# Performance work log

Hardware: AMD Instinct MI355X
Metric: run time of the kernel (lower is better)

The kernel has to match this reference:

```python
"""Hybrid decoder trunk: 4 interleaved layers alternating two causal token mixers.

Layer i uses mixer (i mod 2): even layers = widened short gated convolution mixer (LFM2 style),
odd layers = widened dilated sliding-window attention (LongNet mixture of dilations) with QK-norm
and a T5 relative-position bias table shared by all attention layers. Each layer is a single
pre-RMSNorm residual sub-layer whose branch carries a Mamba-style SiLU gate path.

Inputs:  x (BATCH, SEQ, D_MODEL) float32 plus per-layer weights (see setup_inputs).
Output:  (BATCH, SEQ, D_MODEL) residual stream after DEPTH layers.
"""
import math
import jax, jax.numpy as jnp
from jax import lax

D_MODEL = 1024
BATCH = 4
SEQ = 4096
DEPTH = 4

N_MIXERS = 2
CONV_EXPAND = 2
CONV_WIDTH = D_MODEL * CONV_EXPAND
CONV_K = 3
HEAD_DIM = 64
HEADS_PER_GROUP = D_MODEL // HEAD_DIM
DILATED_GROUPS = ((128, 1), (512, 4), (2048, 16))
N_GROUPS = len(DILATED_GROUPS)
ATTN_WIDTH = HEADS_PER_GROUP * HEAD_DIM
QKV_COLS = N_GROUPS * 3 * ATTN_WIDTH
BLOCK = 128
N_BUCKETS = 32
MAX_DISTANCE = 2048
EPS = 1e-6
N_CONV_LAYERS = (DEPTH + 1) // 2
N_ATTN_LAYERS = DEPTH // 2


def rms_norm(x, g):
    xf = x.astype(jnp.float32)
    y = xf * lax.rsqrt(jnp.mean(xf * xf, axis=-1, keepdims=True) + EPS)
    return (y * g.astype(jnp.float32)).astype(x.dtype)


def t5_bucket(dist):
    """Causal T5 bucket of a non-negative token distance (int32)."""
    max_exact = N_BUCKETS // 2
    d = jnp.maximum(dist, 1).astype(jnp.float32)
    large = max_exact + (jnp.log(d / max_exact) / math.log(MAX_DISTANCE / max_exact)
                         * (N_BUCKETS - max_exact)).astype(jnp.int32)
    large = jnp.minimum(large, N_BUCKETS - 1)
    return jnp.where(dist < max_exact, dist, large)


def short_conv_mixer(h, w_in, w_conv, w_out):
    """y = W_out( silu(z) * B * conv3(C * u) ), causal depthwise width-3 conv.
    h: (B,S,D); w_in: (D, 4*E); w_conv: (K, E); w_out: (E, D)."""
    S = h.shape[1]
    proj = h @ w_in
    b_gate, c_gate, u, z = jnp.split(proj, 4, axis=-1)
    v = c_gate * u
    vp = jnp.pad(v, ((0, 0), (CONV_K - 1, 0), (0, 0)))
    conv = sum(w_conv[k] * vp[:, k:k + S] for k in range(CONV_K))
    y = b_gate * conv * jax.nn.silu(z)
    return y @ w_out


def dilated_group_attention(q, k, v, bias_tab, window, dilation):
    """Causal dilated sliding-window attention for one head group.
    Query t attends to keys t - dilation*j, j = 0..window/dilation, gathered by stride:
    the sequence is split into `dilation` residue classes, each a dense sub-sequence on which
    the pattern is a causal local window, evaluated with banded 128-query blocks.
    q,k,v: (B,S,H,Dh); bias_tab: (N_BUCKETS, H).
    Returns out (B,S,H,Dh) and log softmax denominator lse (B,S,H) in float32."""
    B, S, H, Dh = q.shape
    L = S // dilation
    nb = -(-L // BLOCK)
    Lp = nb * BLOCK
    span = window // dilation

    def to_sub(t):
        t = t.reshape(B, L, dilation, H, Dh).transpose(0, 2, 3, 1, 4)
        t = jnp.pad(t, ((0, 0), (0, 0), (0, 0), (0, Lp - L), (0, 0)))
        return t.reshape(B, dilation, H, nb, BLOCK, Dh)

    def band(t):
        prev = jnp.pad(t, ((0, 0), (0, 0), (0, 0), (1, 0), (0, 0), (0, 0)))[:, :, :, :-1]
        return jnp.concatenate([prev, t], axis=4)

    qs = to_sub(q)
    kb = band(to_sub(k))
    vb = band(to_sub(v))
    logits = jnp.einsum('brhnqd,brhnkd->brhnqk', qs, kb).astype(jnp.float32) * (HEAD_DIM ** -0.5)

    a = jnp.arange(BLOCK)[:, None]
    kk = jnp.arange(2 * BLOCK)[None, :]
    step = BLOCK + a - kk
    blk = jnp.arange(nb)[:, None, None]
    key_pos = (blk - 1) * BLOCK + kk[None]
    valid = (step >= 0) & (step <= span) & (key_pos >= 0)
    bucket = t5_bucket(jnp.clip(step, 0, span) * dilation)
    bias = bias_tab.astype(jnp.float32)[bucket].transpose(2, 0, 1)[:, None]

    logits = jnp.where(valid, logits + bias, -jnp.inf)
    lse = jax.nn.logsumexp(logits, axis=-1)
    probs = jnp.exp(logits - lse[..., None])
    out = jnp.einsum('brhnqk,brhnkd->brhnqd', probs.astype(v.dtype), vb)

    out = out.reshape(B, dilation, H, Lp, Dh)[:, :, :, :L]
    out = out.transpose(0, 3, 1, 2, 4).reshape(B, S, H, Dh)
    lse = lse.reshape(B, dilation, H, Lp)[:, :, :, :L]
    lse = lse.transpose(0, 3, 1, 2).reshape(B, S, H)
    return out, lse


def dilated_attention_mixer(h, w_in, q_gain, k_gain, w_out, rel_bias):
    """Single combined projection -> 3 dilation groups (q,k,v each) + SiLU gate path.
    Group outputs of the same head slot are merged weighted by their softmax denominators.
    h: (B,S,D); w_in: (D, QKV_COLS + ATTN_WIDTH); q_gain/k_gain: (G, Dh);
    w_out: (ATTN_WIDTH, D); rel_bias: (N_BUCKETS, G*H)."""
    B, S, _ = h.shape
    proj = h @ w_in
    qkv = proj[..., :QKV_COLS].reshape(B, S, N_GROUPS, 3, HEADS_PER_GROUP, HEAD_DIM)
    z = proj[..., QKV_COLS:]
    outs, lses = [], []
    for g, (window, dilation) in enumerate(DILATED_GROUPS):
        q = rms_norm(qkv[:, :, g, 0], q_gain[g])
        k = rms_norm(qkv[:, :, g, 1], k_gain[g])
        bias_g = rel_bias[:, g * HEADS_PER_GROUP:(g + 1) * HEADS_PER_GROUP]
        o, l = dilated_group_attention(q, k, qkv[:, :, g, 2], bias_g, window, dilation)
        outs.append(o)
        lses.append(l)
    alpha = jax.nn.softmax(jnp.stack(lses, axis=0), axis=0)
    o = jnp.sum(alpha[..., None] * jnp.stack(outs, axis=0).astype(jnp.float32), axis=0)
    y = o.reshape(B, S, ATTN_WIDTH).astype(h.dtype) * jax.nn.silu(z)
    return y @ w_out


def setup_inputs(seed: int = 0) -> dict:
    key = jax.random.key(seed)
    ks = jax.random.split(key, 12)
    f32 = jnp.float32
    nc, na = N_CONV_LAYERS, N_ATTN_LAYERS
    x = jax.random.normal(ks[0], (BATCH, SEQ, D_MODEL), f32)
    conv_norm = 1.0 + 0.1 * jax.random.normal(ks[1], (nc, D_MODEL), f32)
    conv_w_in = jax.random.normal(ks[2], (nc, D_MODEL, 4 * CONV_WIDTH), f32) * D_MODEL ** -0.5
    conv_w = jax.random.normal(ks[3], (nc, CONV_K, CONV_WIDTH), f32) * CONV_K ** -0.5
    conv_w_out = jax.random.normal(ks[4], (nc, CONV_WIDTH, D_MODEL), f32) * CONV_WIDTH ** -0.5
    attn_norm = 1.0 + 0.1 * jax.random.normal(ks[5], (na, D_MODEL), f32)
    attn_w_in = jax.random.normal(ks[6], (na, D_MODEL, QKV_COLS + ATTN_WIDTH), f32) * D_MODEL ** -0.5
    attn_q_gain = 1.0 + 0.1 * jax.random.normal(ks[7], (na, N_GROUPS, HEAD_DIM), f32)
    attn_k_gain = 1.0 + 0.1 * jax.random.normal(ks[8], (na, N_GROUPS, HEAD_DIM), f32)
    attn_w_out = jax.random.normal(ks[9], (na, ATTN_WIDTH, D_MODEL), f32) * ATTN_WIDTH ** -0.5
    rel_bias = 0.5 * jax.random.normal(ks[10], (N_BUCKETS, N_GROUPS * HEADS_PER_GROUP), f32)
    return {"x": x, "conv_norm": conv_norm, "conv_w_in": conv_w_in, "conv_w": conv_w,
            "conv_w_out": conv_w_out, "attn_norm": attn_norm, "attn_w_in": attn_w_in,
            "attn_q_gain": attn_q_gain, "attn_k_gain": attn_k_gain, "attn_w_out": attn_w_out,
            "rel_bias": rel_bias}


def reference(x, conv_norm, conv_w_in, conv_w, conv_w_out, attn_norm, attn_w_in,
              attn_q_gain, attn_k_gain, attn_w_out, rel_bias):
    for i in range(DEPTH):
        j = i // N_MIXERS
        if i % N_MIXERS == 0:
            h = rms_norm(x, conv_norm[j])
            x = x + short_conv_mixer(h, conv_w_in[j], conv_w[j], conv_w_out[j])
        else:
            h = rms_norm(x, attn_norm[j])
            x = x + dilated_attention_mixer(h, attn_w_in[j], attn_q_gain[j], attn_k_gain[j],
                                            attn_w_out[j], rel_bias)
    return x
```

## Files before the change

### kernel.hip

```cpp
#include <hip/hip_runtime.h>
#include <cstdio>
#include <cstdint>
#include <cmath>
#define MK_PER_PHASE 0
#define OPT_C1 1
#define OPT_RES 1
#define OPT_A1 1
#define OPT_A3 1
#define OPT_A2 1
#define FUSE_CONV 1
#define RES_BF16 1
namespace pg8 {
#define PG8_LAS __attribute__((address_space(3)))
typedef unsigned short bf16_t;
typedef short bf16x8 __attribute__((ext_vector_type(8)));
typedef float f32x4 __attribute__((ext_vector_type(4)));
typedef unsigned u32x4 __attribute__((ext_vector_type(4)));
constexpr int BM = 256, BK = 64, HALF = 128, HTB = HALF * BK * 2  , STAGE_BYTES = 8 * HTB, NXCD = 8, WGM = 8;

__host__ __device__ __forceinline__ int lds_byte(int r, int c) { const int st = (r >> 4) * 2 + (c >> 5), rr = r & 15, cc = c & 31, ob = rr * 64 + cc * 2; return st * 1024 + (ob ^ (((ob >> 9) & 1) << 5)); }
__host__ __device__ __forceinline__ void stage_rc(int b, int& R, int& C) { const int st = b / 1024, sb = b % 1024, swz = sb ^ (((sb >> 9) & 1) << 5); R = (st >> 1) * 16 + swz / 64; C = (st & 1) * 32 + (swz % 64) / 2; }
__host__ __device__ __forceinline__ int perm32(int rho) { const int n = rho >> 4, i = rho & 15; return 8 * (i >> 2) + 4 * n + (i & 3); }

struct Unit { int pm, pn; };
struct Gemm { const bf16_t* A; const bf16_t* Bt; int M, N, K; };

struct StaticOrder {
    int nM, nN, nwg, G, c;
    __host__ __device__ void init(int M, int N, int G_, int c_) { nM = M / BM; nN = N / BM; nwg = nM * nN; G = G_; c = c_; }
    __host__ __device__ bool next(int i, Unit& u) const {
        const long L = (long)i * G + c; if (L >= nwg) return false;
        int wgid = (int)L; { const int q = nwg / NXCD, r = nwg % NXCD, xcd = wgid % NXCD, off = wgid / NXCD; wgid = (xcd < r ? xcd * (q + 1) : r * (q + 1) + (xcd - r) * q) + off; }
        const int nig = WGM * nN, gid = wgid / nig, fm = gid * WGM, gsz = (nM - fm) < WGM ? (nM - fm) : WGM;
        u.pm = fm + ((wgid % nig) % gsz); u.pn = (wgid % nig) / gsz; return true;
    }
    __device__ __forceinline__ void a_ready(const Unit&) const {}
    __device__ __forceinline__ void done(const Unit&) const {}
};

__device__ __forceinline__ unsigned cvt_pk_bf16(float lo, float hi) { unsigned r; asm volatile("v_cvt_pk_bf16_f32 %0, %1, %2" : "=v"(r) : "v"(lo), "v"(hi)); return r; }
typedef float f32x2 __attribute__((ext_vector_type(2)));

template <class Epi, class Sched, bool ALIGN_EPI = false, bool SP2 = false>
__device__ __forceinline__ void gemm_phase(PG8_LAS unsigned char* lds, const Gemm g, const Sched& S, const Epi& E) {
    const int tid = threadIdx.x, wid = __builtin_amdgcn_readfirstlane(tid >> 6), lane = tid & 63, wr = wid >> 2, wc = wid & 3, fr = lane & 15, fq = lane >> 4;
    const int K = g.K, nt = K / BK;
    unsigned voffA[2], voffB[2];
#pragma unroll
    for (int i = 0; i < 2; ++i) { int R, C; stage_rc(tid * 16 + i * 8192, R, C); const int Rb = Epi::PERM ? ((R & ~31) + perm32(R & 31)) : R;
        voffA[i] = (unsigned)(R * K + C) * 2u; voffB[i] = (unsigned)(Rb * K + C) * 2u; }
    const size_t kstep = (size_t)(BK * 2);
    const size_t hstep = (size_t)HALF * K * 2;
    const size_t tstep = 2 * hstep;
    const unsigned ldsw = (unsigned)wid * 1024u;
    const int aoff = lds_byte(wr * 64 + fr, fq * 8), boff = lds_byte(wc * 32 + fr, fq * 8);
#define PG8_SA(b, h) (((b) * 2 + (h)) * HTB)
#define PG8_SB(b, h) ((4 + (b) * 2 + (h)) * HTB)
#define PG8_STAGE(bufoff, gbase, voff) do { _Pragma("unroll") for (int _i = 0; _i < 2; ++_i) \
        __builtin_amdgcn_global_load_lds((const unsigned*)((const char*)(gbase) + (voff)[_i]), (PG8_LAS unsigned*)(lds + (bufoff) + ldsw + _i * 8192), 16, 0, 0); } while (0)
#define PG8_LDA(dst, b, h) do { _Pragma("unroll") for (int m = 0; m < 4; ++m) _Pragma("unroll") for (int k = 0; k < 2; ++k) dst[m][k] = *(const PG8_LAS bf16x8*)(lds + PG8_SA(b, h) + aoff + m * 2048 + k * 1024); } while (0)
#define PG8_LDB(dst, b, h) do { _Pragma("unroll") for (int n = 0; n < 2; ++n) _Pragma("unroll") for (int k = 0; k < 2; ++k) dst[n][k] = *(const PG8_LAS bf16x8*)(lds + PG8_SB(b, h) + boff + n * 2048 + k * 1024); } while (0)
#define PG8_MMA(ai, bj, At, Bt) do { __builtin_amdgcn_s_setprio(1); _Pragma("unroll") for (int m = 0; m < 4; ++m) _Pragma("unroll") for (int n = 0; n < 2; ++n) _Pragma("unroll") for (int k = 0; k < 2; ++k) \
        acc[ai][bj][m][n] = __builtin_amdgcn_mfma_f32_16x16x32_bf16(Bt[n][k], At[m][k], acc[ai][bj][m][n], 0, 0, 0); __builtin_amdgcn_s_setprio(0); } while (0)
#define PG8_WAIT_V(n) asm volatile("s_waitcnt vmcnt(" #n ")" ::: "memory")
#define PG8_WAIT_L(n) asm volatile("s_waitcnt lgkmcnt(" #n ")" ::: "memory")
#define PG8_BAR __builtin_amdgcn_s_barrier()
#define PG8_SCHED __builtin_amdgcn_sched_barrier(0)
    Unit cur, nxt; int ui = 0;
    if (!S.next(0, cur)) return;
    f32x4 acc[2][2][4][2];
#pragma unroll
    for (int a = 0; a < 2; ++a)
#pragma unroll
        for (int b = 0; b < 2; ++b)
#pragma unroll
            for (int m = 0; m < 4; ++m)
#pragma unroll
                for (int n = 0; n < 2; ++n) acc[a][b][m][n] = (f32x4){0.f, 0.f, 0.f, 0.f};
    bf16x8 At[4][2], B0[2][2], B1[2][2];
    const char* cA = (const char*)g.A + (size_t)cur.pm * tstep; const char* cB = (const char*)g.Bt + (size_t)cur.pn * tstep;
    S.a_ready(cur);
    if constexpr (SP2) {
        PG8_STAGE(PG8_SB(0, 0), cB, voffB); PG8_STAGE(PG8_SB(0, 1), cB + hstep, voffB); PG8_STAGE(PG8_SA(0, 0), cA, voffA); PG8_STAGE(PG8_SA(0, 1), cA + hstep, voffA);
        E.begin(lds, S, tid);
        if (wr == 1) PG8_BAR;
        PG8_WAIT_V(2); PG8_BAR;
        PG8_STAGE(PG8_SB(1, 0), cB + kstep, voffB); PG8_STAGE(PG8_SA(1, 0), cA + kstep, voffA); PG8_STAGE(PG8_SB(1, 1), cB + hstep + kstep, voffB);
        PG8_WAIT_V(6); PG8_BAR;
    } else {
        PG8_STAGE(PG8_SB(0, 0), cB, voffB); PG8_STAGE(PG8_SA(0, 0), cA, voffA); PG8_STAGE(PG8_SB(0, 1), cB + hstep, voffB); PG8_STAGE(PG8_SA(0, 1), cA + hstep, voffA);
        if (wr == 1) PG8_BAR;
        PG8_WAIT_V(4); PG8_BAR;
        PG8_STAGE(PG8_SB(1, 0), cB + kstep, voffB); PG8_STAGE(PG8_SA(1, 0), cA + kstep, voffA); PG8_STAGE(PG8_SB(1, 1), cB + hstep + kstep, voffB);
        PG8_WAIT_V(6); PG8_BAR;
    }
    for (;;) {
        const bool has_next = S.next(ui + 1, nxt);
        const char* nA = has_next ? (const char*)g.A + (size_t)nxt.pm * tstep : cA; const char* nB = has_next ? (const char*)g.Bt + (size_t)nxt.pn * tstep : cB;
        for (int t = 0; t < nt; t += 2) {
            const bool last = (t == nt - 2);
            const char* a1 = cA + (size_t)(t + 1) * kstep;
            const char* a2 = last ? nA : cA + (size_t)(t + 2) * kstep; const char* b2 = last ? nB : cB + (size_t)(t + 2) * kstep;
            const char* a3 = a2 + kstep; const char* b3 = b2 + kstep;
            if (last && has_next) S.a_ready(nxt);
            if constexpr (SP2) {
            PG8_LDB(B0, 0, 0); PG8_LDB(B1, 0, 1); PG8_SCHED; PG8_LDA(At, 0, 0); PG8_STAGE(PG8_SA(1, 1), a1 + hstep, voffA);
            PG8_WAIT_V(8); PG8_WAIT_L(0); PG8_BAR; PG8_MMA(0, 0, At, B0); PG8_MMA(0, 1, At, B1); PG8_BAR; PG8_SCHED;
            PG8_LDA(At, 0, 1); PG8_STAGE(PG8_SB(0, 0), b2, voffB); PG8_STAGE(PG8_SB(0, 1), b2 + hstep, voffB); PG8_STAGE(PG8_SA(0, 0), a2, voffA);
            PG8_WAIT_V(8); PG8_WAIT_L(0); PG8_BAR; PG8_MMA(1, 0, At, B0); PG8_MMA(1, 1, At, B1); PG8_BAR; PG8_SCHED;
            PG8_LDB(B0, 1, 0); PG8_LDB(B1, 1, 1); PG8_SCHED; PG8_LDA(At, 1, 0); PG8_STAGE(PG8_SA(0, 1), a2 + hstep, voffA);
            PG8_WAIT_V(8); PG8_WAIT_L(0); PG8_BAR; PG8_MMA(0, 0, At, B0); PG8_MMA(0, 1, At, B1); PG8_BAR; PG8_SCHED;
            PG8_LDA(At, 1, 1); PG8_STAGE(PG8_SB(1, 0), b3, voffB); PG8_STAGE(PG8_SB(1, 1), b3 + hstep, voffB); PG8_STAGE(PG8_SA(1, 0), a3, voffA);
            PG8_WAIT_V(8); PG8_WAIT_L(0); PG8_BAR; PG8_MMA(1, 0, At, B0); PG8_MMA(1, 1, At, B1); PG8_BAR; PG8_SCHED;
            } else {
            PG8_LDB(B0, 0, 0); PG8_SCHED; PG8_LDA(At, 0, 0); PG8_STAGE(PG8_SA(1, 1), a1 + hstep, voffA);
            PG8_WAIT_L(8); PG8_BAR; PG8_WAIT_L(0); PG8_MMA(0, 0, At, B0); PG8_BAR; PG8_SCHED;
            PG8_LDB(B1, 0, 1); PG8_STAGE(PG8_SB(0, 0), b2, voffB);
            PG8_BAR; PG8_WAIT_L(0); PG8_MMA(0, 1, At, B1); PG8_BAR;
            PG8_LDA(At, 0, 1); PG8_STAGE(PG8_SA(0, 0), a2, voffA);
            PG8_BAR; PG8_WAIT_L(0); PG8_MMA(1, 0, At, B0); PG8_BAR; PG8_SCHED;
            PG8_STAGE(PG8_SB(0, 1), b2 + hstep, voffB);
            PG8_WAIT_V(6); PG8_BAR; PG8_MMA(1, 1, At, B1); PG8_BAR;
            PG8_LDB(B0, 1, 0); PG8_SCHED; PG8_LDA(At, 1, 0); PG8_STAGE(PG8_SA(0, 1), a2 + hstep, voffA);
            PG8_WAIT_L(8); PG8_BAR; PG8_WAIT_L(0); PG8_MMA(0, 0, At, B0); PG8_BAR; PG8_SCHED;
            PG8_LDB(B1, 1, 1); PG8_STAGE(PG8_SB(1, 0), b3, voffB);
            PG8_BAR; PG8_WAIT_L(0); PG8_MMA(0, 1, At, B1); PG8_BAR;
            PG8_LDA(At, 1, 1); PG8_STAGE(PG8_SA(1, 0), a3, voffA);
            PG8_BAR; PG8_WAIT_L(0); PG8_MMA(1, 0, At, B0); PG8_BAR; PG8_SCHED;
            PG8_STAGE(PG8_SB(1, 1), b3 + hstep, voffB);
            PG8_WAIT_V(6); PG8_BAR; PG8_MMA(1, 1, At, B1); PG8_BAR;
            }
        }
        if constexpr (ALIGN_EPI) { if (wr == 0) PG8_BAR; }
        if constexpr (!Epi::AFTER_DRAIN) { E(acc, cur, wr, wc, fr, fq, ui); S.done(cur); }
        if (!has_next) break;
#pragma unroll
        for (int a = 0; a < 2; ++a)
#pragma unroll
            for (int b = 0; b < 2; ++b)
#pragma unroll
                for (int m = 0; m < 4; ++m)
#pragma unroll
                    for (int n = 0; n < 2; ++n) acc[a][b][m][n] = (f32x4){0.f, 0.f, 0.f, 0.f};
        cur = nxt; cA = nA; cB = nB; ++ui;
        if constexpr (ALIGN_EPI) { if (wr == 1) PG8_BAR; }
    }
    PG8_WAIT_V(0);
    if constexpr (!ALIGN_EPI) { if (wr == 0) PG8_BAR; }
    PG8_BAR;
    if constexpr (Epi::AFTER_DRAIN) { E.fused(acc, cur, wr, wc, fr, fq, lds, wid, lane); S.done(cur); }
#undef PG8_SA
#undef PG8_SB
#undef PG8_STAGE
#undef PG8_LDA
#undef PG8_LDB
#undef PG8_MMA
#undef PG8_WAIT_V
#undef PG8_WAIT_L
#undef PG8_BAR
#undef PG8_SCHED
}
}

constexpr int BATCH = 4, SEQ = 4096, DM = 1024, MROWS = BATCH * SEQ;
constexpr int CE = 2048, CN = 4 * CE;
constexpr int NH = 16, HD = 64, NG = 3, QKVC = 9216, AN = 10240;
constexpr float EPS = 1e-6f, LOG2E = 1.4426950408889634f, QSCALE = 0.125f * LOG2E;
constexpr int NPHASE = 23;

constexpr size_t MiB = 1u << 20;
constexpr size_t WS_CTL = 0, CTL_ZERO_BYTES = 1 * MiB;
constexpr size_t WS_SSQ = 1 * MiB;
constexpr size_t WS_W1 = 2 * MiB, WS_W2 = 34 * MiB, WS_W3 = 42 * MiB, WS_W4 = 82 * MiB;
constexpr size_t WS_LSE = 86 * MiB;
constexpr size_t WS_BIAS = 89 * MiB;
constexpr size_t WS_XB = 90 * MiB;
constexpr size_t WS_CV = 122 * MiB, WS_CG = 186 * MiB;
constexpr size_t WS_QO = 122 * MiB;
constexpr size_t WS_K = 218 * MiB, WS_V = 250 * MiB, WS_Y = WS_K;
constexpr size_t WS_END = 282 * MiB;
constexpr size_t WS_SIDE = 316 * MiB;
constexpr int CW_TMO = 0, CW_BAR = 4096;

#define GAS __attribute__((address_space(1)))
#define LAS __attribute__((address_space(3)))
typedef unsigned short bf16;
typedef unsigned v4u __attribute__((ext_vector_type(4)));
typedef unsigned v2u __attribute__((ext_vector_type(2)));
typedef float f32x4 __attribute__((ext_vector_type(4)));
typedef short bf16x8 __attribute__((ext_vector_type(8)));
typedef GAS unsigned gu32;
#define RLX_AGENT __ATOMIC_RELAXED, __HIP_MEMORY_SCOPE_AGENT
#define LDS_WAIT() asm volatile("s_waitcnt lgkmcnt(0)" ::: "memory")
#define VM_WAIT() asm volatile("s_waitcnt vmcnt(0)" ::: "memory")
__device__ __forceinline__ unsigned f2bf(float f) { unsigned u = __builtin_bit_cast(unsigned, f); return (u + 0x7fffu + ((u >> 16) & 1u)) >> 16; }
typedef float f32x2_t __attribute__((ext_vector_type(2))); typedef __bf16 bf16x2_t __attribute__((ext_vector_type(2)));
__device__ __forceinline__ unsigned pk2(float lo, float hi) { f32x2_t v = {lo, hi}; bf16x2_t b = __builtin_convertvector(v, bf16x2_t); return __builtin_bit_cast(unsigned, b); }
__device__ __forceinline__ float bf2f(unsigned h) { return __builtin_bit_cast(float, h << 16); }
__device__ __forceinline__ float bflo(unsigned w) { return __builtin_bit_cast(float, w << 16); }
__device__ __forceinline__ float bfhi(unsigned w) { return __builtin_bit_cast(float, w & 0xffff0000u); }
__device__ __forceinline__ float sigmoidf_(float z) { return __builtin_amdgcn_rcpf(1.0f + __builtin_amdgcn_exp2f(-z * LOG2E)); }
__device__ __forceinline__ float row_rs(const float* ssq, int row) {
    const f32x4* p = (const f32x4*)(ssq + (size_t)row * 16);
    const f32x4 s = (p[0] + p[1]) + (p[2] + p[3]);
    return 1.0f / sqrtf(((s.x + s.y) + (s.z + s.w)) * (1.0f / DM) + EPS);
}
__device__ __forceinline__ float wave_sum(float v) {
#pragma unroll
    for (int o = 1; o < 64; o <<= 1) v += __shfl_xor(v, o);
    return v;
}
__device__ __forceinline__ int t5_bucket(int d) {
    if (d < 16) return d;
    int b = 15;
    b += (d >= 16); b += (d >= 22); b += (d >= 30); b += (d >= 40); b += (d >= 54); b += (d >= 73); b += (d >= 99); b += (d >= 134);
    b += (d >= 182); b += (d >= 246); b += (d >= 332); b += (d >= 450); b += (d >= 609); b += (d >= 825); b += (d >= 1117); b += (d >= 1513);
    return b;
}

#define XB_TMO      128
#define XB_XCNT(j)  (256  + 64 * (j))
#define XB_XSUB(j)  (1280 + 64 * (j))
#define XB_XGEN(j)  (2304 + 64 * (j))
#define XB_TOP      3328
#define XB_TOPGEN   3392
#define XCD_BAR_WORDS 3456
#define XB_SPIN_CAP (1u << 18)

__device__ __forceinline__ unsigned xb_ld(unsigned* p)              { return __hip_atomic_load(p, __ATOMIC_RELAXED, __HIP_MEMORY_SCOPE_AGENT); }
__device__ __forceinline__ unsigned xb_add(unsigned* p, unsigned v) { return __hip_atomic_fetch_add(p, v, __ATOMIC_RELAXED, __HIP_MEMORY_SCOPE_AGENT); }
__device__ __forceinline__ unsigned xb_xcc_id() { return (unsigned)__builtin_amdgcn_s_getreg((3 << 11) | 20) & 0xFu; }
#define XB_SPIN(cond, bar) do { unsigned _sp = 0; while (cond) { __builtin_amdgcn_s_sleep(1); \
    if ((++_sp & 255u) == 0u) { if (xb_ld(&(bar)[XB_TMO])) break; if (_sp > XB_SPIN_CAP) { atomicAdd(&(bar)[XB_TMO], 1u); break; } } } } while (0)

struct XcdBarrier {
    unsigned* bar; unsigned x;
    volatile LAS unsigned* st;
};

__device__ __forceinline__ XcdBarrier xcd_barrier_post(unsigned* bar, volatile LAS unsigned* st) {
    XcdBarrier b; b.bar = bar; b.x = xb_xcc_id(); b.st = st;
    if (threadIdx.x == 0) (void)xb_add(&bar[XB_XCNT(b.x)], 1u);
    return b;
}
__device__ __forceinline__ void xcd_barrier_complete(unsigned* bar, unsigned x, unsigned& nloc, unsigned& nx) {
    const unsigned G = gridDim.x * gridDim.y * gridDim.z;
    unsigned sum, cnt, mine, sp = 0u;
    for (;;) {
        sum = 0u; cnt = 0u; mine = 0u;
#pragma unroll
        for (unsigned j = 0; j < 16; ++j) { const unsigned c = xb_ld(&bar[XB_XCNT(j)]); sum += c; cnt += (c > 0u) ? 1u : 0u; mine = (j == x) ? c : mine; }
        if (sum == G) break;
        __builtin_amdgcn_s_sleep(1);
        if ((++sp & 255u) == 0u) { if (xb_ld(&bar[XB_TMO])) break; if (sp > XB_SPIN_CAP) { atomicAdd(&bar[XB_TMO], 1u); break; } }
    }
    nloc = mine > 0u ? mine : 1u; nx = cnt > 0u ? cnt : 1u;
}

__device__ __forceinline__ void xcd_barrier(const XcdBarrier& b) {
    asm volatile("s_waitcnt vmcnt(0)" ::: "memory");
    __syncthreads();
    if (threadIdx.x == 0) {
        unsigned* bar = b.bar;
        __builtin_amdgcn_s_waitcnt(0);
        unsigned nloc = b.st[0], nx = b.st[1];
        if (nloc == 0u) { xcd_barrier_complete(bar, b.x, nloc, nx); b.st[0] = nloc; b.st[1] = nx; }
        const unsigned old = xb_add(&bar[XB_XSUB(b.x)], 1u);
        const unsigned gen = old / nloc;
        if (old + 1u == (gen + 1u) * nloc) {
            __builtin_amdgcn_fence(__ATOMIC_RELEASE, "agent");
            asm volatile("s_waitcnt vmcnt(0)" ::: "memory");
            const unsigned og = xb_add(&bar[XB_TOP], 1u);
            const unsigned tg = og / nx;
            if (og + 1u == (tg + 1u) * nx) xb_add(&bar[XB_TOPGEN], 1u);
            else XB_SPIN(xb_ld(&bar[XB_TOPGEN]) == tg, bar);
            __builtin_amdgcn_fence(__ATOMIC_ACQUIRE, "agent");
            xb_add(&bar[XB_XGEN(b.x)], 1u);
            asm volatile("s_waitcnt vmcnt(0)" ::: "memory");
        } else {
            XB_SPIN(xb_ld(&bar[XB_XGEN(b.x)]) == gen, bar);
            __builtin_amdgcn_fence(__ATOMIC_ACQUIRE, "agent");
            asm volatile("s_waitcnt vmcnt(0)" ::: "memory");
        }
    }
    __syncthreads();
}

#ifndef DUP_EPI
#define DUP_EPI 0
#endif
namespace epi {
using pg8::Unit; using pg8::bf16_t;

__device__ __forceinline__ void rows_rs(const float* ssq, int row0  , int fq, float (&rs)[2][4]) {
    f32x4 pp[2][4];
#pragma unroll
    for (int ai = 0; ai < 2; ++ai)
#pragma unroll
        for (int m = 0; m < 4; ++m) pp[ai][m] = *(const f32x4*)(ssq + (size_t)(row0 + ai * 128 + m * 16) * 16 + 4 * fq);
#pragma unroll
    for (int ai = 0; ai < 2; ++ai)
#pragma unroll
        for (int m = 0; m < 4; ++m) { float t = (pp[ai][m][0] + pp[ai][m][1]) + (pp[ai][m][2] + pp[ai][m][3]); t += __shfl_xor(t, 16); t += __shfl_xor(t, 32); rs[ai][m] = __builtin_amdgcn_rsqf(t * (1.0f / DM) + EPS); }
}
struct ConvIn {
    static constexpr bool PERM = false, AFTER_DRAIN = false, DUP = (DUP_EPI != 0);
    const float* ssq; bf16_t* V; bf16_t* G;
    template <class Sched> __device__ __forceinline__ void begin(LAS unsigned char*, const Sched&, int) const {}
    __device__ __forceinline__ void operator()(const f32x4 (&acc)[2][2][4][2], const Unit& u, int wr, int wc, int fr, int fq, int) const {
        const int ch0 = u.pn * 64 + wc * 16 + 4 * fq;
        float rsv[2][4]; rows_rs(ssq, u.pm * 256 + wr * 64 + fr, fq, rsv);
#pragma unroll
        for (int ai = 0; ai < 2; ++ai)
#pragma unroll
            for (int m = 0; m < 4; ++m) {
                const int row = u.pm * 256 + ai * 128 + wr * 64 + m * 16 + fr;
                const float rs = rsv[ai][m];
                const f32x4 b = acc[ai][0][m][0] * rs, c = acc[ai][0][m][1] * rs, uu = acc[ai][1][m][0] * rs, z = acc[ai][1][m][1] * rs;
                const f32x4 v = c * uu;
                f32x4 g;
#pragma unroll
                for (int i = 0; i < 4; ++i) g[i] = b[i] * z[i] * sigmoidf_(z[i]);
                v2u wv, wg; wv.x = pk2(v[0], v[1]); wv.y = pk2(v[2], v[3]); wg.x = pk2(g[0], g[1]); wg.y = pk2(g[2], g[3]);
                *(v2u*)(V + (size_t)row * CE + ch0) = wv;
                *(v2u*)(G + (size_t)row * CE + ch0) = wg;
            }
    }
};


constexpr int RSTAB_OFF = 152832, GTAB_OFF = 161024;
template <class Sched> __device__ __forceinline__ void fill_rstab(LAS unsigned char* lds, const float* ssq, const Sched& S, int tid) {
    LAS float* tab = (LAS float*)(lds + RSTAB_OFF);
    Unit u;
    for (int i = tid >> 8; i < 8 && S.next(i, u); i += 2) {
        const f32x4* p = (const f32x4*)(ssq + (size_t)(u.pm * 256 + (tid & 255)) * 16);
        const f32x4 s = (p[0] + p[1]) + (p[2] + p[3]);
        tab[i * 256 + (tid & 255)] = __builtin_amdgcn_rsqf(((s[0] + s[1]) + (s[2] + s[3])) * (1.0f / DM) + EPS);
    }
}
__device__ __forceinline__ void tab_rs(LAS unsigned char* lds, int ui, int wr, int fr, float (&rs)[2][4]) {
    const LAS float* tab = (const LAS float*)(lds + RSTAB_OFF) + ui * 256 + wr * 64 + fr;
#pragma unroll
    for (int ai = 0; ai < 2; ++ai)
#pragma unroll
        for (int m = 0; m < 4; ++m) rs[ai][m] = tab[ai * 128 + m * 16];
}
struct ConvFused {
    static constexpr bool PERM = false, AFTER_DRAIN = false, DUP = false;
    const float* ssq; bf16_t* Y; const float* cw; float* side; LAS unsigned char* xch;
    static __device__ __forceinline__ f32x4 unpk(v2u p) { return (f32x4){bflo(p.x), bfhi(p.x), bflo(p.y), bfhi(p.y)}; }
    template <class Sched> __device__ __forceinline__ void begin(LAS unsigned char* lds, const Sched& S, int tid) const { fill_rstab(lds, ssq, S, tid); }
    __device__ __forceinline__ void operator()(const f32x4 (&acc)[2][2][4][2], const Unit& u, int wr, int wc, int fr, int fq, int ui) const {
        const int ch0 = u.pn * 64 + wc * 16 + 4 * fq;
        float rsv[2][4]; tab_rs(xch - 131072, ui, wr, fr, rsv);
        const f32x4 w0 = *(const f32x4*)(cw + ch0), w1 = *(const f32x4*)(cw + CE + ch0), w2 = *(const f32x4*)(cw + 2 * CE + ch0);
        v2u vq[2][4]; f32x4 gt[2][4];
#pragma unroll
        for (int ai = 0; ai < 2; ++ai)
#pragma unroll
            for (int m = 0; m < 4; ++m) {
                const float rs = rsv[ai][m];
                const f32x4 b = acc[ai][0][m][0] * rs, c = acc[ai][0][m][1] * rs, uu = acc[ai][1][m][0] * rs, z = acc[ai][1][m][1] * rs;
                const f32x4 v = c * uu;
                vq[ai][m].x = pk2(v[0], v[1]); vq[ai][m].y = pk2(v[2], v[3]);
#pragma unroll
                for (int i = 0; i < 4; ++i) gt[ai][m][i] = b[i] * z[i] * sigmoidf_(z[i]);
            }
        LAS unsigned char* my = xch + (wr * 4 + wc) * 2720 + fq * 8;
        LAS unsigned char* other = xch + ((1 - wr) * 4 + wc) * 2720 + fq * 8;
        const bool seq_start = (u.pm & 15) == 0;
        if (fr >= 14) {
            const int hr = fr - 14;
            *(LAS v2u*)(other + ((wr == 0 ? 0 : 66) + hr) * 40) = vq[0][3];
            if (wr == 0) *(LAS v2u*)(other + (66 + hr) * 40) = vq[1][3];
            else *(f32x4*)(side + ((size_t)u.pm * 6 + 4 + hr) * CE + ch0) = unpk(vq[1][3]);
        }
        if (wr == 0 && fr < 2) *(LAS v2u*)(my + fr * 40) = (v2u){0u, 0u};
#pragma unroll
        for (int m = 0; m < 4; ++m) *(LAS v2u*)(my + (2 + 16 * m + fr) * 40) = vq[0][m];
        asm volatile("s_waitcnt lgkmcnt(0)\n\ts_barrier" ::: "memory");
#pragma unroll
        for (int ai = 0; ai < 2; ++ai) {
            if (ai == 1) {
#pragma unroll
                for (int m = 0; m < 4; ++m) *(LAS v2u*)(my + (2 + 16 * m + fr) * 40) = vq[1][m];
                asm volatile("s_waitcnt lgkmcnt(0)" ::: "memory");
            }
#pragma unroll
            for (int m = 0; m < 4; ++m) {
                const int k = 16 * m + fr;
                int r1 = k + 1, r2 = k;
                if (ai == 1) { if (k < 1) r1 = 67; if (k < 2) r2 = 66 + k; }
                const f32x4 p1 = unpk(*(const LAS v2u*)(my + r1 * 40)), p2 = unpk(*(const LAS v2u*)(my + r2 * 40)), v = unpk(vq[ai][m]);
#ifdef DBG_NOPREV
                const f32x4 cv = w2 * v + (w1 * p1 + w0 * p2) * 0.0f;
#else
                const f32x4 cv = w2 * v + w1 * p1 + w0 * p2;
#endif
#ifdef DBG_Y0
                const f32x4 y = gt[ai][m] * cv * 0.0f;
#else
                const f32x4 y = gt[ai][m] * cv;
#endif
                const int row = u.pm * 256 + ai * 128 + wr * 64 + k;
                v2u wy; wy.x = pk2(y[0], y[1]); wy.y = pk2(y[2], y[3]);
                *(v2u*)(Y + (size_t)row * CE + ch0) = wy;
                if (ai == 0 && m == 0 && wr == 0 && fr < 2 && !seq_start) {
                    *(f32x4*)(side + ((size_t)u.pm * 6 + fr) * CE + ch0) = gt[0][0];
                    *(f32x4*)(side + ((size_t)u.pm * 6 + 2 + fr) * CE + ch0) = cv;
                }
            }
        }
    }
};
struct Resid {
    static constexpr bool PERM = false, AFTER_DRAIN = false, DUP = false;
    const float* xin; float* xout; bf16_t* xb; float* ssq;
    template <class Sched> __device__ __forceinline__ void begin(LAS unsigned char*, const Sched&, int) const {}
    __device__ __forceinline__ void operator()(const f32x4 (&acc)[2][2][4][2], const Unit& u, int wr, int wc, int fr, int fq, int) const {
        const int col0 = u.pn * 256 + wc * 32 + 4 * fq;
        const size_t off0 = (size_t)(u.pm * 256 + wr * 64 + fr) * DM + col0;
        f32x4 pre[4][2][2];
#pragma unroll
        for (int i = 0; i < 4; ++i)
#pragma unroll
            for (int bj = 0; bj < 2; ++bj)
#pragma unroll
                for (int n = 0; n < 2; ++n) pre[i][bj][n] = *(const f32x4*)(xin + off0 + (size_t)(16 * i) * DM + bj * 128 + n * 16);
#pragma unroll
        for (int i = 0; i < 8; ++i) {
            const int ai = i >> 2, m = i & 3;
            const size_t off = off0 + (size_t)(ai * 128 + m * 16) * DM;
            float ss = 0.f; f32x4 xn[2][2];
#pragma unroll
            for (int bj = 0; bj < 2; ++bj)
#pragma unroll
                for (int n = 0; n < 2; ++n) { xn[bj][n] = pre[i & 3][bj][n] + acc[ai][bj][m][n]; const f32x4 t = xn[bj][n]; ss += (t[0] * t[0] + t[1] * t[1]) + (t[2] * t[2] + t[3] * t[3]); }
            if (i < 4) {
#pragma unroll
                for (int bj = 0; bj < 2; ++bj)
#pragma unroll
                    for (int n = 0; n < 2; ++n) pre[i & 3][bj][n] = *(const f32x4*)(xin + off + (size_t)128 * DM + bj * 128 + n * 16);
            }
#pragma unroll
            for (int bj = 0; bj < 2; ++bj)
#pragma unroll
                for (int n = 0; n < 2; ++n) {
                    *(f32x4*)(xout + off + bj * 128 + n * 16) = xn[bj][n];
                    v2u w; w.x = pk2(xn[bj][n][0], xn[bj][n][1]); w.y = pk2(xn[bj][n][2], xn[bj][n][3]);
                    *(v2u*)(xb + off + bj * 128 + n * 16) = w;
                }
            ss += __shfl_xor(ss, 16); ss += __shfl_xor(ss, 32);
            if (fq == 0) ssq[(size_t)(u.pm * 256 + ai * 128 + wr * 64 + m * 16 + fr) * 16 + u.pn * 4 + wc] = ss;
        }
    }
};
template <int MODE> struct ResidB {
    static constexpr bool PERM = false, AFTER_DRAIN = false, DUP = false;
    const float* xin; float* xout; bf16_t* xb; float* ssq;
    template <class Sched> __device__ __forceinline__ void begin(LAS unsigned char*, const Sched&, int) const {}
    __device__ __forceinline__ void operator()(const f32x4 (&acc)[2][2][4][2], const Unit& u, int wr, int wc, int fr, int fq, int) const {
        const int col0 = u.pn * 256 + wc * 32 + 4 * fq;
        const size_t off0 = (size_t)(u.pm * 256 + wr * 64 + fr) * DM + col0;
        if constexpr (MODE == 0) {
            f32x4 pre[4][2][2];
#pragma unroll
            for (int i = 0; i < 4; ++i)
#pragma unroll
                for (int bj = 0; bj < 2; ++bj)
#pragma unroll
                    for (int n = 0; n < 2; ++n) pre[i][bj][n] = *(const f32x4*)(xin + off0 + (size_t)(16 * i) * DM + bj * 128 + n * 16);
#pragma unroll
            for (int i = 0; i < 8; ++i) {
                const int ai = i >> 2, m = i & 3;
                const size_t off = off0 + (size_t)(ai * 128 + m * 16) * DM;
                float ss = 0.f; f32x4 xn[2][2];
#pragma unroll
                for (int bj = 0; bj < 2; ++bj)
#pragma unroll
                    for (int n = 0; n < 2; ++n) { xn[bj][n] = pre[i & 3][bj][n] + acc[ai][bj][m][n]; const f32x4 t = xn[bj][n]; ss += (t[0] * t[0] + t[1] * t[1]) + (t[2] * t[2] + t[3] * t[3]); }
                if (i < 4) {
#pragma unroll
                    for (int bj = 0; bj < 2; ++bj)
#pragma unroll
                        for (int n = 0; n < 2; ++n) pre[i & 3][bj][n] = *(const f32x4*)(xin + off + (size_t)128 * DM + bj * 128 + n * 16);
                }
#pragma unroll
                for (int bj = 0; bj < 2; ++bj)
#pragma unroll
                    for (int n = 0; n < 2; ++n) { v2u w; w.x = pk2(xn[bj][n][0], xn[bj][n][1]); w.y = pk2(xn[bj][n][2], xn[bj][n][3]); *(v2u*)(xb + off + bj * 128 + n * 16) = w; }
                ss += __shfl_xor(ss, 16); ss += __shfl_xor(ss, 32);
                if (fq == 0) ssq[(size_t)(u.pm * 256 + ai * 128 + wr * 64 + m * 16 + fr) * 16 + u.pn * 4 + wc] = ss;
            }
        } else {
            v2u pre[8][2][2];
#pragma unroll
            for (int i = 0; i < 8; ++i)
#pragma unroll
                for (int bj = 0; bj < 2; ++bj)
#pragma unroll
                    for (int n = 0; n < 2; ++n) pre[i][bj][n] = *(const v2u*)(xb + off0 + (size_t)((i >> 2) * 128 + (i & 3) * 16) * DM + bj * 128 + n * 16);
#pragma unroll
            for (int i = 0; i < 8; ++i) {
                const int ai = i >> 2, m = i & 3;
                const size_t off = off0 + (size_t)(ai * 128 + m * 16) * DM;
                float ss = 0.f;
#pragma unroll
                for (int bj = 0; bj < 2; ++bj)
#pragma unroll
                    for (int n = 0; n < 2; ++n) {
                        const v2u p = pre[i][bj][n];
                        const f32x4 t = (f32x4){bflo(p.x), bfhi(p.x), bflo(p.y), bfhi(p.y)} + acc[ai][bj][m][n];
                        if constexpr (MODE == 2) { *(f32x4*)(xout + off + bj * 128 + n * 16) = t; }
                        else { ss += (t[0] * t[0] + t[1] * t[1]) + (t[2] * t[2] + t[3] * t[3]); v2u w; w.x = pk2(t[0], t[1]); w.y = pk2(t[2], t[3]); *(v2u*)(xb + off + bj * 128 + n * 16) = w; }
                    }
                if constexpr (MODE != 2) {
                    ss += __shfl_xor(ss, 16); ss += __shfl_xor(ss, 32);
                    if (fq == 0) ssq[(size_t)(u.pm * 256 + ai * 128 + wr * 64 + m * 16 + fr) * 16 + u.pn * 4 + wc] = ss;
                }
            }
        }
    }
};
struct QKV {
    static constexpr bool PERM = true, AFTER_DRAIN = false, DUP = (DUP_EPI != 0);
    const float* ssq; bf16_t* Q; bf16_t* K; bf16_t* Vv; const float* qg; const float* kg; LAS unsigned char* lds0;
    template <class Sched> __device__ __forceinline__ void begin(LAS unsigned char* lds, const Sched& S, int tid) const {
        fill_rstab(lds, ssq, S, tid);
        if (tid < 128) ((LAS float*)(lds + GTAB_OFF))[tid] = tid < 64 ? qg[tid] * QSCALE : kg[tid - 64];
    }
    __device__ __forceinline__ void operator()(const f32x4 (&acc)[2][2][4][2], const Unit& u, int wr, int wc, int fr, int fq, int ui) const {
        const int which = u.pn >> 2, h = (u.pn & 3) * 4 + wc;
        bf16_t* base = Q + (ptrdiff_t)(which == 1) * (K - Q) + (ptrdiff_t)(which == 2) * (Vv - Q);
        const LAS float* gp = (const LAS float*)(lds0 + GTAB_OFF) + (which == 1 ? 64 : 0); const float gsc = 1.0f; const bool nrm = which < 2;
        const f32x4 g00 = *(const LAS f32x4*)(gp + 8 * fq), g01 = *(const LAS f32x4*)(gp + 8 * fq + 4), g10 = *(const LAS f32x4*)(gp + 32 + 8 * fq), g11 = *(const LAS f32x4*)(gp + 32 + 8 * fq + 4);
        float rsv[2][4]; tab_rs(lds0, ui, wr, fr, rsv);
#pragma unroll
        for (int ai = 0; ai < 2; ++ai)
#pragma unroll
            for (int m = 0; m < 4; ++m) {
                const int row = u.pm * 256 + ai * 128 + wr * 64 + m * 16 + fr;
                const float rs = rsv[ai][m];
                f32x4 v[2][2]; float ss = 0.f;
#pragma unroll
                for (int bj = 0; bj < 2; ++bj)
#pragma unroll
                    for (int n = 0; n < 2; ++n) { v[bj][n] = acc[ai][bj][m][n] * rs; const f32x4 t = v[bj][n]; ss += (t[0] * t[0] + t[1] * t[1]) + (t[2] * t[2] + t[3] * t[3]); }
                ss += __shfl_xor(ss, 16); ss += __shfl_xor(ss, 32);
                const float rn = gsc * __builtin_amdgcn_rsqf(ss * (1.0f / HD) + EPS);
#pragma unroll
                for (int bj = 0; bj < 2; ++bj) {
                    f32x4 a = v[bj][0], b = v[bj][1];
                    if (nrm) { a = a * (bj == 0 ? g00 : g10) * rn; b = b * (bj == 0 ? g01 : g11) * rn; }
                    v4u w; w.x = pk2(a[0], a[1]); w.y = pk2(a[2], a[3]); w.z = pk2(b[0], b[1]); w.w = pk2(b[2], b[3]);
                    *(v4u*)(base + (size_t)row * DM + h * HD + 32 * bj + 8 * fq) = w;
                }
            }
    }
};
struct ZMerge {
    static constexpr bool PERM = true, AFTER_DRAIN = false, DUP = false;
    const float* ssq; const bf16_t* O0; const bf16_t* O1; const bf16_t* O2; const float* lse; bf16_t* Y;
    struct RowIn { v4u a[2], b[2], c[2]; f32x4 sq; float l0, l1, l2; };
    __device__ __forceinline__ void load_row(RowIn& r, int row, int h, int fq) const {
        const size_t off = (size_t)row * DM + h * HD + 8 * fq;
        r.sq = *(const f32x4*)(ssq + (size_t)row * 16 + 4 * fq);
        r.l0 = lse[((size_t)0 * MROWS + row) * 16 + h]; r.l1 = lse[((size_t)1 * MROWS + row) * 16 + h]; r.l2 = lse[((size_t)2 * MROWS + row) * 16 + h];
#pragma unroll
        for (int bj = 0; bj < 2; ++bj) { r.a[bj] = *(const v4u*)(O0 + off + 32 * bj); r.b[bj] = *(const v4u*)(O1 + off + 32 * bj); r.c[bj] = *(const v4u*)(O2 + off + 32 * bj); }
    }
    template <class Sched> __device__ __forceinline__ void begin(LAS unsigned char*, const Sched&, int) const {}
    __device__ __forceinline__ void operator()(const f32x4 (&acc)[2][2][4][2], const Unit& u, int wr, int wc, int fr, int fq, int) const {
        const int h = u.pn * 4 + wc, row0 = u.pm * 256 + wr * 64 + fr;
        RowIn in[2];
        load_row(in[0], row0, h, fq);
#pragma unroll
        for (int i = 0; i < 8; ++i) {
            const int ai = i >> 2, m = i & 3, row = row0 + ai * 128 + m * 16;
            if (i + 1 < 8) load_row(in[(i + 1) & 1], row0 + ((i + 1) >> 2) * 128 + ((i + 1) & 3) * 16, h, fq);
            const RowIn& r = in[i & 1];
            float tq = (r.sq[0] + r.sq[1]) + (r.sq[2] + r.sq[3]); tq += __shfl_xor(tq, 16); tq += __shfl_xor(tq, 32);
            const float rs = __builtin_amdgcn_rsqf(tq * (1.0f / DM) + EPS);
            const float mx = fmaxf(r.l0, fmaxf(r.l1, r.l2));
            float w0 = __builtin_amdgcn_exp2f(r.l0 - mx), w1 = __builtin_amdgcn_exp2f(r.l1 - mx), w2 = __builtin_amdgcn_exp2f(r.l2 - mx);
            const float inv = __builtin_amdgcn_rcpf(w0 + w1 + w2); w0 *= inv; w1 *= inv; w2 *= inv;
#pragma unroll
            for (int bj = 0; bj < 2; ++bj) {
                const v4u a = r.a[bj], b = r.b[bj], c = r.c[bj];
                float o[8];
#pragma unroll
                for (int k = 0; k < 4; ++k) { o[2 * k] = w0 * bflo(a[k]) + w1 * bflo(b[k]) + w2 * bflo(c[k]); o[2 * k + 1] = w0 * bfhi(a[k]) + w1 * bfhi(b[k]) + w2 * bfhi(c[k]); }
                const f32x4 z0 = acc[ai][bj][m][0] * rs, z1 = acc[ai][bj][m][1] * rs;
                float y[8];
#pragma unroll
                for (int k = 0; k < 4; ++k) { y[k] = o[k] * z0[k] * sigmoidf_(z0[k]); y[4 + k] = o[4 + k] * z1[k] * sigmoidf_(z1[k]); }
                v4u w; w.x = pk2(y[0], y[1]); w.y = pk2(y[2], y[3]); w.z = pk2(y[4], y[5]); w.w = pk2(y[6], y[7]);
                *(v4u*)(Y + (size_t)row * DM + h * HD + 32 * bj + 8 * fq) = w;
            }
        }
    }
};
}

namespace naive {
template <class AL, class BL, class EP>
__device__ __forceinline__ void gemm_tile(LAS float* sm, int K, int row0, const AL& al, const BL& bl, const EP& ep) {
    const int tid = threadIdx.x, tx = tid & 15, ty = tid >> 4;
    LAS float* sA = sm; LAS float* sB = sm + 16 * 132;
    float acc[4][4];
#pragma unroll
    for (int i = 0; i < 4; ++i)
#pragma unroll
        for (int j = 0; j < 4; ++j) acc[i][j] = 0.f;
    for (int k0 = 0; k0 < K; k0 += 16) {
#pragma unroll
        for (int i = 0; i < 4; ++i) { const int idx = tid + 512 * i, r = idx >> 4, kk = idx & 15; sA[kk * 132 + r] = al(row0 + r, k0 + kk); }
#pragma unroll
        for (int i = 0; i < 2; ++i) { const int idx = tid + 512 * i, kk = idx >> 6, c = idx & 63; sB[kk * 68 + c] = bl(k0 + kk, c); }
        __syncthreads();
#pragma unroll
        for (int kk = 0; kk < 16; ++kk) {
            float a[4], b[4];
#pragma unroll
            for (int i = 0; i < 4; ++i) a[i] = sA[kk * 132 + ty * 4 + i];
#pragma unroll
            for (int j = 0; j < 4; ++j) b[j] = sB[kk * 68 + tx + 16 * j];
#pragma unroll
            for (int i = 0; i < 4; ++i)
#pragma unroll
                for (int j = 0; j < 4; ++j) acc[i][j] = fmaf(a[i], b[j], acc[i][j]);
        }
        __syncthreads();
    }
#pragma unroll
    for (int i = 0; i < 4; ++i) ep(row0 + ty * 4 + i, tx, acc[i][0], acc[i][1], acc[i][2], acc[i][3]);
}
struct ALbf { const bf16* A; int ld; __device__ __forceinline__ float operator()(int r, int k) const { return bf2f(A[(size_t)r * ld + k]); } };
__device__ __forceinline__ float red16(float v) { v += __shfl_xor(v, 1); v += __shfl_xor(v, 2); v += __shfl_xor(v, 4); v += __shfl_xor(v, 8); return v; }

struct BLc1 { const float* w; const float* nrm; int ct; __device__ __forceinline__ float operator()(int k, int c) const { return w[(size_t)k * CN + (c >> 4) * CE + ct * 16 + (c & 15)] * nrm[k]; } };
struct EPc1 { const float* ssq; bf16* V; bf16* G; int ct;
    __device__ __forceinline__ void operator()(int row, int tx, float a0, float a1, float a2, float a3) const {
        const float rs = row_rs(ssq, row); const float b = a0 * rs, c = a1 * rs, u = a2 * rs, z = a3 * rs;
        const int e = ct * 16 + tx; V[(size_t)row * CE + e] = (bf16)f2bf(c * u); G[(size_t)row * CE + e] = (bf16)f2bf(b * z * sigmoidf_(z)); } };
__device__ __forceinline__ void c1(LAS float* sm, const bf16* xb, const float* ssq, const float* w, const float* nrm, bf16* V, bf16* G, int bid, int nb) {
    const int nct = CE / 16, ntile = (MROWS / 128) * nct;
    for (int t = bid; t < ntile; t += nb) { const int rt = t / nct, ct = t % nct; gemm_tile(sm, DM, rt * 128, ALbf{xb, DM}, BLc1{w, nrm, ct}, EPc1{ssq, V, G, ct}); }
}
struct BLres { const float* w; int ct; __device__ __forceinline__ float operator()(int k, int c) const { return w[(size_t)k * DM + ct * 64 + c]; } };
struct EPres { const float* xin; float* xout; bf16* xb; float* ssq; int ct;
    __device__ __forceinline__ void operator()(int row, int tx, float a0, float a1, float a2, float a3) const {
        const size_t o = (size_t)row * DM + ct * 64 + tx;
        const float x0 = xin[o] + a0, x1 = xin[o + 16] + a1, x2 = xin[o + 32] + a2, x3 = xin[o + 48] + a3;
        xout[o] = x0; xout[o + 16] = x1; xout[o + 32] = x2; xout[o + 48] = x3;
        xb[o] = (bf16)f2bf(x0); xb[o + 16] = (bf16)f2bf(x1); xb[o + 32] = (bf16)f2bf(x2); xb[o + 48] = (bf16)f2bf(x3);
        const float ss = red16((x0 * x0 + x1 * x1) + (x2 * x2 + x3 * x3));
        if (tx == 0) ssq[(size_t)row * 16 + ct] = ss; } };
__device__ __forceinline__ void resid(LAS float* sm, const bf16* A, int K, const float* w, const float* xin, float* xout, bf16* xb, float* ssq, int bid, int nb) {
    const int ntile = (MROWS / 128) * 16;
    for (int t = bid; t < ntile; t += nb) { const int rt = t / 16, ct = t % 16; gemm_tile(sm, K, rt * 128, ALbf{A, K}, BLres{w, ct}, EPres{xin, xout, xb, ssq, ct}); }
}
struct BLa1 { const float* w; const float* nrm; int col0; __device__ __forceinline__ float operator()(int k, int c) const { return w[(size_t)k * AN + col0 + c] * nrm[k]; } };
struct EPa1 { const float* ssq; bf16* dst; const float* gain; float sc; int h;
    __device__ __forceinline__ void operator()(int row, int tx, float a0, float a1, float a2, float a3) const {
        const float rs = row_rs(ssq, row); float v0 = a0 * rs, v1 = a1 * rs, v2 = a2 * rs, v3 = a3 * rs;
        const float ss = red16((v0 * v0 + v1 * v1) + (v2 * v2 + v3 * v3));
        if (gain) { const float rn = sc / sqrtf(ss * (1.0f / HD) + EPS); v0 *= rn * gain[tx]; v1 *= rn * gain[tx + 16]; v2 *= rn * gain[tx + 32]; v3 *= rn * gain[tx + 48]; }
        const size_t o = (size_t)row * DM + h * HD + tx;
        dst[o] = (bf16)f2bf(v0); dst[o + 16] = (bf16)f2bf(v1); dst[o + 32] = (bf16)f2bf(v2); dst[o + 48] = (bf16)f2bf(v3); } };
__device__ __forceinline__ void a1(LAS float* sm, const bf16* xb, const float* ssq, const float* w, const float* nrm, int g, const float* qg, const float* kg, bf16* Q, bf16* K, bf16* V, int bid, int nb) {
    const int ntile = (MROWS / 128) * 48;
    for (int t = bid; t < ntile; t += nb) { const int rt = t / 48, ct = t % 48, which = ct / 16, h = ct % 16;
        gemm_tile(sm, DM, rt * 128, ALbf{xb, DM}, BLa1{w, nrm, g * 3072 + which * 1024 + h * 64},
                  EPa1{ssq, which == 0 ? Q : (which == 1 ? K : V), which == 0 ? qg : (which == 1 ? kg : nullptr), which == 0 ? QSCALE : 1.0f, h}); }
}
struct EPa3 { const float* ssq; const bf16* O0; const bf16* O1; const bf16* O2; const float* lse; bf16* Y; int h;
    __device__ __forceinline__ void operator()(int row, int tx, float a0, float a1, float a2, float a3) const {
        const float rs = row_rs(ssq, row);
        const float l0 = lse[((size_t)0 * MROWS + row) * 16 + h], l1 = lse[((size_t)1 * MROWS + row) * 16 + h], l2 = lse[((size_t)2 * MROWS + row) * 16 + h];
        const float mx = fmaxf(l0, fmaxf(l1, l2)); float w0 = exp2f(l0 - mx), w1 = exp2f(l1 - mx), w2 = exp2f(l2 - mx); const float inv = 1.0f / (w0 + w1 + w2); w0 *= inv; w1 *= inv; w2 *= inv;
        const float zz[4] = {a0 * rs, a1 * rs, a2 * rs, a3 * rs};
#pragma unroll
        for (int j = 0; j < 4; ++j) { const size_t o = (size_t)row * DM + h * HD + tx + 16 * j;
            const float ov = w0 * bf2f(O0[o]) + w1 * bf2f(O1[o]) + w2 * bf2f(O2[o]); Y[o] = (bf16)f2bf(ov * zz[j] * sigmoidf_(zz[j])); } } };
__device__ __forceinline__ void a3(LAS float* sm, const bf16* xb, const float* ssq, const float* w, const float* nrm, const bf16* O0, const bf16* O1, const bf16* O2, const float* lse, bf16* Y, int bid, int nb) {
    const int ntile = (MROWS / 128) * 16;
    for (int t = bid; t < ntile; t += nb) { const int rt = t / 16, h = t % 16; gemm_tile(sm, DM, rt * 128, ALbf{xb, DM}, BLa1{w, nrm, QKVC + h * 64}, EPa3{ssq, O0, O1, O2, lse, Y, h}); }
}
__device__ __forceinline__ void a2(bf16* QO, const bf16* K, const bf16* V, const float* biasT  , float* lse  , int dil, int gtid, int gthreads) {
    for (int idx = gtid; idx < MROWS * NH; idx += gthreads) {
        const int row = idx >> 4, h = idx & 15, t = row & (SEQ - 1);
        bf16* qp = QO + (size_t)row * DM + h * HD;
        float q[64], o[64];
#pragma unroll
        for (int c = 0; c < 8; ++c) { const v4u w = *(const v4u*)(qp + 8 * c);
#pragma unroll
            for (int i = 0; i < 4; ++i) { q[8 * c + 2 * i] = bflo(w[i]); q[8 * c + 2 * i + 1] = bfhi(w[i]); } }
#pragma unroll
        for (int d = 0; d < 64; ++d) o[d] = 0.f;
        float m = -INFINITY, l = 0.f;
        for (int j = 0; j <= 128; ++j) {
            const int tk = t - dil * j; if (tk < 0) break;
            const size_t ko = (size_t)(row - dil * j) * DM + h * HD;
            float s = 0.f;
#pragma unroll
            for (int c = 0; c < 8; ++c) { const v4u w = *(const v4u*)(K + ko + 8 * c);
#pragma unroll
                for (int i = 0; i < 4; ++i) { s = fmaf(q[8 * c + 2 * i], bflo(w[i]), s); s = fmaf(q[8 * c + 2 * i + 1], bfhi(w[i]), s); } }
            s += biasT[h * 132 + j];
            const float mn = fmaxf(m, s), f = exp2f(m - mn), p = exp2f(s - mn);
            l = l * f + p; m = mn;
#pragma unroll
            for (int c = 0; c < 8; ++c) { const v4u w = *(const v4u*)(V + ko + 8 * c);
#pragma unroll
                for (int i = 0; i < 4; ++i) { o[8 * c + 2 * i] = o[8 * c + 2 * i] * f + p * bflo(w[i]); o[8 * c + 2 * i + 1] = o[8 * c + 2 * i + 1] * f + p * bfhi(w[i]); } }
        }
        const float il = 1.0f / l;
#pragma unroll
        for (int c = 0; c < 8; ++c) { v4u w;
#pragma unroll
            for (int i = 0; i < 4; ++i) w[i] = pk2(o[8 * c + 2 * i] * il, o[8 * c + 2 * i + 1] * il);
            *(v4u*)(qp + 8 * c) = w; }
        lse[(size_t)row * 16 + h] = m + log2f(l);
    }
}
}

template <int MODE> __device__ __forceinline__ int wt_dest_row(int n) {
    if (MODE == 1) { const int type = n >> 11, e = n & 2047, pn = e >> 6, el = e & 63; return 256 * pn + 128 * (type >> 1) + 32 * (el >> 4) + 16 * (type & 1) + (el & 15); }
    if (MODE == 3) { const int blk = n >> 10, r = n & 1023, h = r >> 6, d = r & 63; return blk * 1024 + 256 * (h >> 2) + 128 * (d >> 5) + 32 * (h & 3) + (d & 31); }
    return n;
}
template <int MODE> __device__ __forceinline__ void p0_transpose_item(const float* W, int K, int N, const float* scale, bf16* WT, LAS float* scr  , int item, int lane) {
    const int nblk = N / 64, kb = item / nblk, nb = item % nblk, k0 = 64 * kb, n0 = 64 * nb;
    const int kr = lane >> 4, c4 = lane & 15;
    f32x4 v[16];
#pragma unroll
    for (int i = 0; i < 16; ++i) v[i] = *(const GAS f32x4*)(W + (size_t)(k0 + 4 * i + kr) * N + n0 + 4 * c4);
#pragma unroll
    for (int i = 0; i < 16; ++i) { const float s = scale ? scale[k0 + 4 * i + kr] : 1.0f; LAS float* d = scr + (4 * i + kr) * 65 + 4 * c4;
        d[0] = v[i][0] * s; d[1] = v[i][1] * s; d[2] = v[i][2] * s; d[3] = v[i][3] * s; }
    LDS_WAIT(); asm volatile("" ::: "memory");
    const int c = lane & 7, nl = lane >> 3;
#pragma unroll
    for (int j = 0; j < 8; ++j) { const int n = nl + 8 * j; const LAS float* s = scr + (8 * c) * 65 + n;
        v4u o; o.x = pk2(s[0 * 65], s[1 * 65]); o.y = pk2(s[2 * 65], s[3 * 65]); o.z = pk2(s[4 * 65], s[5 * 65]); o.w = pk2(s[6 * 65], s[7 * 65]);
        *(GAS v4u*)(WT + (size_t)wt_dest_row<MODE>(n0 + n) * K + k0 + 8 * c) = o; }
    LDS_WAIT(); asm volatile("" ::: "memory");
}
struct Ptrs {
    const float *x, *conv_norm, *conv_w_in, *conv_w, *conv_w_out, *attn_norm, *attn_w_in, *q_gain, *k_gain, *attn_w_out, *rel_bias;
    float* out; unsigned char* ws;
};
__device__ __forceinline__ void p0_prologue(const Ptrs& P, LAS unsigned char* lds, int vcu, int G, int wave, int lane, int tid) {
    LAS float* scr = (LAS float*)(lds + wave * 16640);
    const int gw = vcu * 8 + wave, NGW = G * 8;
    bf16* W1 = (bf16*)(P.ws + WS_W1); bf16* W2 = (bf16*)(P.ws + WS_W2); bf16* W3 = (bf16*)(P.ws + WS_W3); bf16* W4 = (bf16*)(P.ws + WS_W4);
    constexpr int I1 = (DM / 64) * (CN / 64), I2 = (CE / 64) * (DM / 64), I3 = (DM / 64) * (AN / 64), I4 = (DM / 64) * (DM / 64), IL = I1 + I2 + I3 + I4;
    for (int it = gw; it < 2 * IL; it += NGW) {
        const int j = it / IL; int r = it % IL;
        if (r < I1) { p0_transpose_item<1>(P.conv_w_in + (size_t)j * DM * CN, DM, CN, P.conv_norm + j * DM, W1 + (size_t)j * CN * DM, scr, r, lane); continue; } r -= I1;
        if (r < I2) { p0_transpose_item<0>(P.conv_w_out + (size_t)j * CE * DM, CE, DM, nullptr, W2 + (size_t)j * DM * CE, scr, r, lane); continue; } r -= I2;
        if (r < I3) { p0_transpose_item<3>(P.attn_w_in + (size_t)j * DM * AN, DM, AN, P.attn_norm + j * DM, W3 + (size_t)j * AN * DM, scr, r, lane); continue; } r -= I3;
        p0_transpose_item<0>(P.attn_w_out + (size_t)j * DM * DM, DM, DM, nullptr, W4 + (size_t)j * DM * DM, scr, r, lane);
    }
    bf16* XB = (bf16*)(P.ws + WS_XB); float* SSQ = (float*)(P.ws + WS_SSQ);
    for (int m = 2 * gw; m < MROWS; m += 2 * NGW) {
        const GAS f32x4* xr = (const GAS f32x4*)(P.x + (size_t)m * DM) + lane;
        GAS v2u* o8 = (GAS v2u*)(XB + (size_t)m * DM) + lane;
        f32x4 v[8];
#pragma unroll
        for (int jj = 0; jj < 8; ++jj) v[jj] = xr[64 * jj];
        float s0 = 0.f, s1 = 0.f;
#pragma unroll
        for (int jj = 0; jj < 8; ++jj) { const f32x4 t = v[jj]; const float q = (t.x * t.x + t.y * t.y) + (t.z * t.z + t.w * t.w); if (jj < 4) s0 += q; else s1 += q;
            v2u w; w.x = pk2(t.x, t.y); w.y = pk2(t.z, t.w); o8[64 * jj] = w; }
        s0 = wave_sum(s0); s1 = wave_sum(s1);
        if (lane < 32) SSQ[(size_t)m * 16 + lane] = lane == 0 ? s0 : (lane == 16 ? s1 : 0.f);
    }
    float* BT = (float*)(P.ws + WS_BIAS);
    for (int i = vcu * 512 + tid; i < NG * NH * 132; i += G * 512) {
        const int g = i / (NH * 132), r = i % (NH * 132), h = r / 132, st = r % 132;
        const int dil = g == 0 ? 1 : (g == 1 ? 4 : 16);
        BT[i] = st <= 128 ? P.rel_bias[t5_bucket(st * dil) * (NG * NH) + g * NH + h] * LOG2E : 0.f;
    }
}
template <bool WRAP> __device__ __forceinline__ void conv_pass(const bf16* V, const bf16* GY, bf16* OUT, const float* cw  , int gtid, int gthreads) {
    for (int idx = gtid; idx < MROWS * (CE / 8); idx += gthreads) {
        const int row = idx / (CE / 8), e0 = (idx % (CE / 8)) * 8, t = row & (SEQ - 1);
        const size_t o = (size_t)row * CE + e0;
        const v4u g = *(const v4u*)(GY + o), v2 = *(const v4u*)(V + o);
        v4u v1 = (v4u){0u, 0u, 0u, 0u}, v0 = (v4u){0u, 0u, 0u, 0u};
        if (t >= 1) v1 = *(const v4u*)(V + o - CE);
        if (t >= 2) v0 = *(const v4u*)(V + o - 2 * CE);
        float w0[8], w1[8], w2[8];
#pragma unroll
        for (int c = 0; c < 2; ++c) { const f32x4 a = *(const f32x4*)(cw + e0 + 4 * c), b = *(const f32x4*)(cw + CE + e0 + 4 * c), d = *(const f32x4*)(cw + 2 * CE + e0 + 4 * c);
#pragma unroll
            for (int i = 0; i < 4; ++i) { w0[4 * c + i] = a[i]; w1[4 * c + i] = b[i]; w2[4 * c + i] = d[i]; } }
        float y[8];
#pragma unroll
        for (int i = 0; i < 4; ++i) {
            y[2 * i] = bflo(g[i]) * (w0[2 * i] * bflo(v0[i]) + w1[2 * i] * bflo(v1[i]) + w2[2 * i] * bflo(v2[i]));
            y[2 * i + 1] = bfhi(g[i]) * (w0[2 * i + 1] * bfhi(v0[i]) + w1[2 * i + 1] * bfhi(v1[i]) + w2[2 * i + 1] * bfhi(v2[i]));
        }
        v4u w; w.x = pk2(y[0], y[1]); w.y = pk2(y[2], y[3]); w.z = pk2(y[4], y[5]); w.w = pk2(y[6], y[7]);
        *(v4u*)(OUT + (WRAP ? (o & (size_t)(16 * 1024 * 1024 - 1)) : o)) = w;
    }
}

__device__ __forceinline__ void conv_fixup(bf16* Y, const float* side, const float* cw, int pm, int tid) {
    if ((pm & 15) == 0) return;
    const int ch = 4 * tid;
    const f32x4 g0 = *(const f32x4*)(side + ((size_t)pm * 6 + 0) * CE + ch), g1 = *(const f32x4*)(side + ((size_t)pm * 6 + 1) * CE + ch);
    const f32x4 c0 = *(const f32x4*)(side + ((size_t)pm * 6 + 2) * CE + ch), c1 = *(const f32x4*)(side + ((size_t)pm * 6 + 3) * CE + ch);
    const f32x4 va = *(const f32x4*)(side + ((size_t)(pm - 1) * 6 + 4) * CE + ch), vb = *(const f32x4*)(side + ((size_t)(pm - 1) * 6 + 5) * CE + ch);
    const f32x4 w0 = *(const f32x4*)(cw + ch), w1 = *(const f32x4*)(cw + CE + ch);
    const f32x4 y0 = g0 * (c0 + w1 * vb + w0 * va), y1 = g1 * (c1 + w0 * vb);
    v2u a, b; a.x = pk2(y0[0], y0[1]); a.y = pk2(y0[2], y0[3]); b.x = pk2(y1[0], y1[1]); b.y = pk2(y1[2], y1[3]);
    *(v2u*)(Y + (size_t)(pm * 256) * CE + ch) = a; *(v2u*)(Y + (size_t)(pm * 256 + 1) * CE + ch) = b;
}

namespace attn {
typedef float f32x16 __attribute__((ext_vector_type(16)));
typedef short s16x4 __attribute__((ext_vector_type(4)));
typedef short v4i16_t __attribute__((ext_vector_type(4)));
constexpr int L_K = 0, L_V = 49152, L_B = 98304, L_O = 118784, L_END = 151552, L_WS = 161536 + 256;
static_assert(L_O + 8 * 4096 == L_END && L_B + 5 * 4096 == L_O, "attention LDS map");
__device__ __forceinline__ int crow(int r, int hi) { return (r & 3) + 8 * (r >> 2) + 4 * hi; }
__device__ __forceinline__ s16x4 vtr(LAS const unsigned char* p) { return __builtin_bit_cast(s16x4, __builtin_amdgcn_ds_read_tr16_b64_v4i16((LAS v4i16_t*)p)); }
__device__ __forceinline__ float swapmax(float m) { auto rr = __builtin_amdgcn_permlane32_swap(__float_as_uint(m), __float_as_uint(m), false, false); return fmaxf(__uint_as_float(rr[0]), __uint_as_float(rr[1])); }
__device__ __forceinline__ float swapsum(float m) { auto rr = __builtin_amdgcn_permlane32_swap(__float_as_uint(m), __float_as_uint(m), false, false); return __uint_as_float(rr[0]) + __uint_as_float(rr[1]); }

#define ATT_BAR() asm volatile("s_waitcnt lgkmcnt(0)\n\ts_barrier" ::: "memory")
__device__ __forceinline__ void glds16(const void* gsrc, unsigned lds_dst) { unsigned keep;
    asm volatile("s_mov_b32 %0, m0\n\ts_mov_b32 m0, %2\n\ts_nop 0\n\tglobal_load_lds_dwordx4 %1, off\n\ts_mov_b32 m0, %0" : "=&s"(keep) : "v"(gsrc), "s"(lds_dst) : "memory"); }
template <int DIL> struct Job {
    int bh, c, n0, h; size_t rowb;
    __device__ __forceinline__ void decode(int id) { constexpr int CPC = (SEQ / DIL) / 256; bh = id >> 4; const int sub = id & 15; c = sub / CPC; n0 = (sub % CPC) * 256; h = bh & 15; rowb = (size_t)(bh >> 4) * SEQ; }
};
template <int DIL, bool ISV> __device__ __forceinline__ void issue_kv(LAS unsigned char* lds, const bf16* src, const Job<DIL>& J, int w, int lane) {
#pragma unroll
    for (int i = 0; i < 6; ++i) {
        const int kb = w * 6 + i, row = kb * 8 + (lane >> 3), pc = lane & 7;
        int pos = J.n0 - 128 + row; pos = pos < 0 ? 0 : pos;
        const size_t ro = (J.rowb + (size_t)pos * DIL + J.c) * DM + J.h * HD;
        const int sw = ISV ? ((((pc >> 2) ^ ((row >> 1) & 1)) * 32) + (pc & 3) * 8) : ((pc ^ ((row >> 1) & 7)) * 8);
        glds16(src + ro + sw, (unsigned)__builtin_amdgcn_readfirstlane((int)((unsigned)(uintptr_t)lds + (ISV ? L_V : L_K) + kb * 1024)));
    }
}
__device__ __forceinline__ void ld16_asm(bf16x8& dst, const bf16* p) { asm volatile("global_load_dwordx4 %0, %1, off" : "=v"(dst) : "v"(p) : "memory"); }

template <int DIL> __device__ __forceinline__ void phase(LAS unsigned char* lds, const bf16* QO, bf16* OUT, const bf16* Kg, const bf16* Vg, const float* biasT  , float* lse  , int vcu, int G) {
    const int tid = threadIdx.x, lane = tid & 63, r32 = lane & 31, hi = lane >> 5;
    const int w = __builtin_amdgcn_readfirstlane(tid >> 6);
    constexpr int NJS = BATCH * NH * 16;
    int id = vcu * 4;
    if (id >= NJS) return;
    Job<DIL> J; J.decode(id);
    bf16x8 q0, q1, q2, q3;
    issue_kv<DIL, false>(lds, Kg, J, w, lane);
    { const bf16* qp = QO + (J.rowb + (size_t)(J.n0 + 32 * w + r32) * DIL + J.c) * DM + J.h * HD + hi * 8; ld16_asm(q0, qp); ld16_asm(q1, qp + 16); ld16_asm(q2, qp + 32); ld16_asm(q3, qp + 48); }
    issue_kv<DIL, true>(lds, Vg, J, w, lane);
    int cur_bh = -1; bool first = true;
    for (;;) {
        const int nid = id + (((id & 3) == 3) ? (G * 4 - 3) : 1);
        const bool has_next = nid < NJS;
        Job<DIL> JN; JN.decode(has_next ? nid : id);
        if (J.bh != cur_bh) {
            cur_bh = J.bh;
#pragma unroll
            for (int i = 0; i < 10; ++i) {
                const int e = tid + 512 * i, j = e >> 10, rem = e & 1023, rg = rem >> 8, ln = (rem & 255) >> 2, i4 = rem & 3;
                const int r = 4 * rg + i4, a = ln & 31, hh = ln >> 5, kk = 32 * j + crow(r, hh), step = 128 + a - kk;
                float val = -INFINITY;
                if (step >= 0 && step <= 128) val = biasT[J.h * 132 + step];
                ((LAS float*)(lds + L_B))[e] = val;
            }
        }
        if (first) { first = false; asm volatile("s_waitcnt vmcnt(6)" : "+v"(q0), "+v"(q1), "+v"(q2), "+v"(q3) :: "memory"); }
        ATT_BAR();
        const int n0 = J.n0, h = J.h, c = J.c; const size_t rowb = J.rowb;
        const size_t qrow = rowb + (size_t)(n0 + 32 * w + r32) * DIL + c;
        const int jstart = (n0 == 0 && w < 4) ? 4 - w : 0;
        f32x16 S[5];
#pragma unroll
        for (int j = 0; j < 5; ++j) {
            if (j < jstart) {
#pragma unroll
                for (int r = 0; r < 16; ++r) S[j][r] = -INFINITY;
            } else {
                f32x16 cinit;
#pragma unroll
                for (int rg = 0; rg < 4; ++rg) { const f32x4 t = *(const LAS f32x4*)(lds + L_B + j * 4096 + rg * 1024 + lane * 16); cinit[4 * rg] = t[0]; cinit[4 * rg + 1] = t[1]; cinit[4 * rg + 2] = t[2]; cinit[4 * rg + 3] = t[3]; }
#pragma unroll
                for (int d0 = 0; d0 < 4; ++d0) {
                    const bf16x8 kf = *(const LAS bf16x8*)(lds + L_K + (32 * w + 32 * j + r32) * 128 + (((2 * d0 + hi) ^ ((r32 >> 1) & 7)) * 16));
                    cinit = __builtin_amdgcn_mfma_f32_32x32x16_bf16(kf, d0 == 0 ? q0 : (d0 == 1 ? q1 : (d0 == 2 ? q2 : q3)), cinit, 0, 0, 0);
                }
                S[j] = cinit;
            }
        }
        ATT_BAR();
        bf16x8 n0q, n1q, n2q, n3q;
        if (has_next) {
            issue_kv<DIL, false>(lds, Kg, JN, w, lane);
            const bf16* qp = QO + (JN.rowb + (size_t)(JN.n0 + 32 * w + r32) * DIL + JN.c) * DM + JN.h * HD + hi * 8; ld16_asm(n0q, qp); ld16_asm(n1q, qp + 16); ld16_asm(n2q, qp + 32); ld16_asm(n3q, qp + 48);
        }
        float m = -INFINITY;
#pragma unroll
        for (int j = 0; j < 5; ++j)
#pragma unroll
            for (int r = 0; r < 16; ++r) m = fmaxf(m, S[j][r]);
        m = swapmax(m);
        float lsum = 0.f;
#pragma unroll
        for (int j = 0; j < 5; ++j)
#pragma unroll
            for (int r = 0; r < 16; ++r) { const float p = __builtin_amdgcn_exp2f(S[j][r] - m); S[j][r] = p; lsum += p; }
        lsum = swapsum(lsum);
        if (has_next) asm volatile("s_waitcnt vmcnt(10)" ::: "memory"); else asm volatile("s_waitcnt vmcnt(0)" ::: "memory");
        ATT_BAR();
        f32x16 o[2];
#pragma unroll
        for (int r = 0; r < 16; ++r) { o[0][r] = 0.f; o[1][r] = 0.f; }
        const int vq = (lane & 15) >> 2, vx = (vq >> 1) & 1;
        const LAS unsigned char* vrow = lds + L_V + (32 * w + 4 * hi + vq) * 128 + ((lane >> 4) & 1) * 32 + (lane & 3) * 8;
        const LAS unsigned char* vbh[2] = {vrow + vx * 64, vrow + (1 - vx) * 64};
#pragma unroll
        for (int j = 0; j < 5; ++j)
#pragma unroll
            for (int s = 0; s < 2; ++s) {
                v4u pw; pw.x = pk2(S[j][8 * s], S[j][8 * s + 1]); pw.y = pk2(S[j][8 * s + 2], S[j][8 * s + 3]); pw.z = pk2(S[j][8 * s + 4], S[j][8 * s + 5]); pw.w = pk2(S[j][8 * s + 6], S[j][8 * s + 7]);
                const bf16x8 pa = __builtin_bit_cast(bf16x8, pw);
#pragma unroll
                for (int d0 = 0; d0 < 2; ++d0) {
                    const s16x4 lo = vtr(vbh[d0] + (32 * j + 16 * s) * 128), hh = vtr(vbh[d0] + (32 * j + 16 * s + 8) * 128);
                    const bf16x8 vf = (bf16x8){lo[0], lo[1], lo[2], lo[3], hh[0], hh[1], hh[2], hh[3]};
                    o[d0] = __builtin_amdgcn_mfma_f32_32x32x16_bf16(pa, vf, o[d0], 0, 0, 0);
                }
            }
        ATT_BAR();
        if (has_next) issue_kv<DIL, true>(lds, Vg, JN, w, lane);
        LAS float* wsf = (LAS float*)(lds + L_WS) + w * 64;
        if (hi == 0) { wsf[r32] = lsum; lse[qrow * 16 + h] = m + log2f(lsum); }
        asm volatile("s_waitcnt lgkmcnt(0)" ::: "memory");
        float rli[16];
#pragma unroll
        for (int r = 0; r < 16; ++r) rli[r] = __builtin_amdgcn_rcpf(wsf[crow(r, hi)]);
        LAS bf16* stg = (LAS bf16*)(lds + L_O) + w * 2048;
#pragma unroll
        for (int r = 0; r < 16; ++r) { const int orow = crow(r, hi);
#pragma unroll
            for (int d0 = 0; d0 < 2; ++d0) stg[orow * 64 + d0 * 32 + r32] = (bf16)(pk2(o[d0][r] * rli[r], 0.f) & 0xffffu); }
        asm volatile("s_waitcnt lgkmcnt(0)" ::: "memory");
#pragma unroll
        for (int i = 0; i < 4; ++i) { const int row = i * 8 + (lane >> 3), ch = lane & 7; const v4u v = *(const LAS v4u*)(stg + row * 64 + ch * 8);
            *(v4u*)(OUT + (rowb + (size_t)(n0 + 32 * w + row) * DIL + c) * DM + h * HD + ch * 8) = v; }
        if (!has_next) break;
        asm volatile("s_waitcnt vmcnt(6)" : "+v"(n0q), "+v"(n1q), "+v"(n2q), "+v"(n3q) :: "memory");
        id = nid; J = JN; q0 = n0q; q1 = n1q; q2 = n2q; q3 = n3q;
    }
    asm volatile("s_waitcnt vmcnt(0) lgkmcnt(0)\n\ts_barrier" ::: "memory");
}
#undef ATT_BAR
}

#ifndef OPT_C1
#define OPT_C1 0
#endif
#ifndef OPT_RES
#define OPT_RES 0
#endif
#ifndef OPT_A1
#define OPT_A1 0
#endif
#ifndef OPT_A2
#define OPT_A2 0
#endif
#ifndef OPT_A3
#define OPT_A3 0
#endif
#ifndef DUP_A2
#define DUP_A2 0
#endif
#ifndef DUP_A1
#define DUP_A1 0
#endif
#ifndef DUP_C1
#define DUP_C1 0
#endif
#ifndef DUP_A3
#define DUP_A3 0
#endif
#ifndef DUP_P0
#define DUP_P0 0
#endif
#ifndef DUP_C3
#define DUP_C3 0
#endif
#ifndef DUP_C2
#define DUP_C2 0
#endif
#ifndef DUP_BAR
#define DUP_BAR 0
#endif
#ifndef FUSE_CONV
#define FUSE_CONV 0
#endif
#ifndef RES_BF16
#define RES_BF16 0
#endif
#ifndef MK_PER_PHASE
#define MK_PER_PHASE 1
#endif
constexpr int LDS_BYTES = 163840;
constexpr int XCH_OFF = 131072;
constexpr int MISC_OFF = 161536;
struct Args { const float* in[11]; float* out; unsigned char* ws; int ph_lo, ph_hi; };

template <int PH> __device__ __forceinline__ void run_phase(const Args& args, LAS unsigned char* lds) {
    const int tid = threadIdx.x, lane = tid & 63, wave = __builtin_amdgcn_readfirstlane(tid >> 6);
    const int G = gridDim.x, bx = blockIdx.x, vcu = (G % 8 == 0) ? (bx % 8) * (G / 8) + bx / 8 : bx;
    unsigned char* ws = args.ws;
    float* SSQ = (float*)(ws + WS_SSQ); bf16* XB = (bf16*)(ws + WS_XB);
    LAS float* smf = (LAS float*)lds;
    const int gtid = vcu * 512 + tid, gthreads = G * 512;
    (void)lane; (void)wave; (void)smf; (void)gtid; (void)gthreads; (void)SSQ; (void)XB;
    if constexpr (PH == 0) {
        Ptrs P;
        P.x = args.in[0]; P.conv_norm = args.in[1]; P.conv_w_in = args.in[2]; P.conv_w = args.in[3]; P.conv_w_out = args.in[4]; P.attn_norm = args.in[5];
        P.attn_w_in = args.in[6]; P.q_gain = args.in[7]; P.k_gain = args.in[8]; P.attn_w_out = args.in[9]; P.rel_bias = args.in[10]; P.out = args.out; P.ws = args.ws;
#if DUP_P0
        p0_prologue(P, lds, vcu, G, wave, lane, tid);
#endif
        p0_prologue(P, lds, vcu, G, wave, lane, tid);
    } else {
        constexpr int p = PH - 1, j = p / 11, s = p % 11;
        if constexpr (s == 0) {
            bf16* CV = (bf16*)(ws + WS_CV); bf16* CG = (bf16*)(ws + WS_CG);
#if OPT_C1
            pg8::Gemm g{XB, (const bf16*)(ws + WS_W1) + (size_t)j * CN * DM, MROWS, CN, DM}; pg8::StaticOrder S; S.init(MROWS, CN, G, bx);
#if FUSE_CONV
            epi::ConvFused E{SSQ, CG, args.in[3] + (size_t)j * 3 * CE, (float*)(ws + WS_SIDE), lds + XCH_OFF};
            pg8::gemm_phase<epi::ConvFused, pg8::StaticOrder, true, true>(lds, g, S, E);
#else
            epi::ConvIn E{SSQ, CV, CG};
#if DUP_C1
            pg8::gemm_phase<epi::ConvIn, pg8::StaticOrder, true, true>(lds, g, S, E);
#endif
            pg8::gemm_phase<epi::ConvIn, pg8::StaticOrder, true, true>(lds, g, S, E);
#endif
#else
            naive::c1(smf, XB, SSQ, args.in[2] + (size_t)j * DM * CN, args.in[1] + j * DM, CV, CG, bx, G);
#endif
        } else if constexpr (s == 1) {
#if !(FUSE_CONV && OPT_C1)
#if DUP_C2
            conv_pass<true>((const bf16*)(ws + WS_CV), (bf16*)(ws + WS_CG), (bf16*)(ws + WS_END), args.in[3] + (size_t)j * 3 * CE, gtid, gthreads);
#endif
            conv_pass<false>((const bf16*)(ws + WS_CV), (bf16*)(ws + WS_CG), (bf16*)(ws + WS_CG), args.in[3] + (size_t)j * 3 * CE, gtid, gthreads);
#endif
        } else if constexpr (s == 2 || s == 10) {
            const bf16* A = (const bf16*)(ws + (s == 2 ? WS_CG : WS_Y)); constexpr int K = s == 2 ? CE : DM;
            const float* xin = (j == 0 && s == 2) ? args.in[0] : args.out;
#if OPT_RES
            pg8::Gemm g{A, (const bf16*)(ws + (s == 2 ? WS_W2 : WS_W4)) + (size_t)j * DM * K, MROWS, DM, K}; pg8::StaticOrder S; S.init(MROWS, DM, G, bx);
#if FUSE_CONV && OPT_C1 && !defined(NOFIX)
            if constexpr (s == 2) { pg8::Unit fu; for (int i = 0; S.next(i, fu); ++i) conv_fixup((bf16*)(ws + WS_CG), (const float*)(ws + WS_SIDE), args.in[3] + (size_t)j * 3 * CE, fu.pm, tid);
                asm volatile("s_waitcnt vmcnt(0)" ::: "memory"); __syncthreads(); }
#endif
#if RES_BF16
            constexpr int RMODE = (j == 0 && s == 2) ? 0 : ((j == 1 && s == 10) ? 2 : 1);
            epi::ResidB<RMODE> E{xin, args.out, XB, SSQ};
            pg8::gemm_phase<epi::ResidB<RMODE>, pg8::StaticOrder, false, true>(lds, g, S, E);
#else
            epi::Resid E{xin, args.out, XB, SSQ};
#if DUP_C3
            if constexpr (j == 0 && s == 2) pg8::gemm_phase<epi::Resid, pg8::StaticOrder, false, true>(lds, g, S, E);
#endif
            pg8::gemm_phase<epi::Resid, pg8::StaticOrder, false, true>(lds, g, S, E);
#endif
#else
            naive::resid(smf, A, K, s == 2 ? args.in[4] + (size_t)j * CE * DM : args.in[9] + (size_t)j * DM * DM, xin, args.out, XB, SSQ, bx, G);
#endif
        } else if constexpr (s == 9) {
            const bf16* O0 = (const bf16*)(ws + WS_QO); const bf16* O1 = O0 + (size_t)MROWS * DM; const bf16* O2 = O1 + (size_t)MROWS * DM;
            float* LSE = (float*)(ws + WS_LSE); bf16* YB = (bf16*)(ws + WS_Y);
#if OPT_A3
            pg8::Gemm g{XB, (const bf16*)(ws + WS_W3) + (size_t)j * AN * DM + (size_t)QKVC * DM, MROWS, DM, DM}; pg8::StaticOrder S; S.init(MROWS, DM, G, bx);
            epi::ZMerge E{SSQ, O0, O1, O2, LSE, YB};
#if DUP_A3
            pg8::gemm_phase<epi::ZMerge, pg8::StaticOrder, false, true>(lds, g, S, E);
#endif
            pg8::gemm_phase<epi::ZMerge, pg8::StaticOrder, false, true>(lds, g, S, E);
#else
            naive::a3(smf, XB, SSQ, args.in[6] + (size_t)j * DM * AN, args.in[5] + j * DM, O0, O1, O2, LSE, YB, bx, G);
#endif
        } else {
            constexpr int g = (s - 3) >> 1; bf16* QO = (bf16*)(ws + WS_QO) + (size_t)g * MROWS * DM;
            bf16* KB = (bf16*)(ws + WS_K); bf16* VB = (bf16*)(ws + WS_V);
            if constexpr (((s - 3) & 1) == 0) {
#if OPT_A1
                pg8::Gemm gm{XB, (const bf16*)(ws + WS_W3) + (size_t)j * AN * DM + (size_t)g * 3072 * DM, MROWS, 3072, DM}; pg8::StaticOrder S; S.init(MROWS, 3072, G, bx);
                epi::QKV E{SSQ, QO, KB, VB, args.in[7] + (j * NG + g) * HD, args.in[8] + (j * NG + g) * HD, lds};
#if DUP_A1
                pg8::gemm_phase<epi::QKV, pg8::StaticOrder, true, true>(lds, gm, S, E);
#endif
                pg8::gemm_phase<epi::QKV, pg8::StaticOrder, true, true>(lds, gm, S, E);
#else
                naive::a1(smf, XB, SSQ, args.in[6] + (size_t)j * DM * AN, args.in[5] + j * DM, g, args.in[7] + (j * NG + g) * HD, args.in[8] + (j * NG + g) * HD, QO, KB, VB, bx, G);
#endif
            } else {
                constexpr int dil = g == 0 ? 1 : (g == 1 ? 4 : 16);
                float* LSE = (float*)(ws + WS_LSE); const float* BT = (const float*)(ws + WS_BIAS);
#if OPT_A2
#if DUP_A2
                attn::phase<dil>(lds, QO, (bf16*)(ws + WS_END), KB, VB, BT + g * NH * 132, LSE + (size_t)g * MROWS * 16, vcu, G);
#endif
                attn::phase<dil>(lds, QO, QO, KB, VB, BT + g * NH * 132, LSE + (size_t)g * MROWS * 16, vcu, G);
#else
                naive::a2(QO, KB, VB, BT + g * NH * 132, LSE + (size_t)g * MROWS * 16, dil, gtid, gthreads);
#endif
            }
        }
    }
}

__global__ void __launch_bounds__(512, 2) mk_fwd(Args args) {
    extern __shared__ __attribute__((aligned(16))) unsigned char lds_raw[];
    LAS unsigned char* lds = (LAS unsigned char*)lds_raw;
    volatile LAS unsigned* MISC = (volatile LAS unsigned*)(lds + MISC_OFF);
    for (int u = threadIdx.x; u < (LDS_BYTES - MISC_OFF) / 4; u += 512) ((LAS unsigned*)(lds + MISC_OFF))[u] = 0u;
    __syncthreads();
    gu32* ctl = (gu32*)(args.ws + WS_CTL);
    XcdBarrier bar; bar.bar = (unsigned*)(ctl + CW_BAR); bar.x = 0; bar.st = nullptr;
    const int lo = args.ph_lo, hi = args.ph_hi;
    if (hi - lo > 1) bar = xcd_barrier_post((unsigned*)(ctl + CW_BAR), MISC + 8);
#ifdef KEEP_NOP_BAR
#define PH_NOP(k) 0
#else
#define PH_NOP(k) (FUSE_CONV && OPT_C1 && (k) > 0 && (((k) - 1) % 11) == 1)
#endif
#if DUP_BAR
#define RUN(k) if (lo <= (k) && (k) < hi && !PH_NOP(k)) { run_phase<(k)>(args, lds); if ((k) + 1 < hi) { xcd_barrier(bar); xcd_barrier(bar); } }
#else
#define RUN(k) if (lo <= (k) && (k) < hi && !PH_NOP(k)) { run_phase<(k)>(args, lds); if ((k) + 1 < hi) xcd_barrier(bar); }
#endif
    RUN(0) RUN(1) RUN(2) RUN(3) RUN(4) RUN(5) RUN(6) RUN(7) RUN(8) RUN(9) RUN(10) RUN(11)
    RUN(12) RUN(13) RUN(14) RUN(15) RUN(16) RUN(17) RUN(18) RUN(19) RUN(20) RUN(21) RUN(22)
#undef RUN
}

extern "C" void kernel_launch(void* const* d_in, const int* in_sizes, int n_in, void* d_out, int out_size, void* d_ws, size_t ws_size, hipStream_t stream) {
    static int grid = 0;
    if (grid == 0) {
        if (n_in != 11 || in_sizes[0] != MROWS * DM || out_size != MROWS * DM || ws_size < WS_END) { fprintf(stderr, "kernel_launch: unexpected shapes (n_in %d, ws %zu); nothing launched\n", n_in, ws_size); grid = -1; return; }
        int dev = 0, cus = 0, per_cu = 0;
        if (hipGetDevice(&dev) != hipSuccess || hipDeviceGetAttribute(&cus, hipDeviceAttributeMultiprocessorCount, dev) != hipSuccess) { grid = -1; return; }
        if (hipFuncSetAttribute((const void*)mk_fwd, hipFuncAttributeMaxDynamicSharedMemorySize, LDS_BYTES) != hipSuccess) { fprintf(stderr, "kernel_launch: hipFuncSetAttribute failed\n"); grid = -1; return; }
        if (hipOccupancyMaxActiveBlocksPerMultiprocessor(&per_cu, (const void*)mk_fwd, 512, LDS_BYTES) != hipSuccess || per_cu < 1) { fprintf(stderr, "kernel_launch: occupancy query says %d blocks per CU; nothing launched\n", per_cu); (void)hipGetLastError(); grid = -1; return; }
        grid = cus;
    }
    if (grid < 0) return;
    (void)hipMemsetAsync((char*)d_ws + WS_CTL, 0, CTL_ZERO_BYTES, stream);
    Args a{};
    for (int i = 0; i < 11; ++i) a.in[i] = (const float*)d_in[i];
    a.out = (float*)d_out; a.ws = (unsigned char*)d_ws;
#if MK_PER_PHASE
    for (int ph = 0; ph < NPHASE; ++ph) { a.ph_lo = ph; a.ph_hi = ph + 1; hipLaunchKernelGGL(mk_fwd, dim3(grid), dim3(512), LDS_BYTES, stream, a); }
#else
    a.ph_lo = 0; a.ph_hi = NPHASE; hipLaunchKernelGGL(mk_fwd, dim3(grid), dim3(512), LDS_BYTES, stream, a);
#endif
}
```

Measured before the change: 1.630 ms.

## Overlap QKV GEMM of next dilation group with attention of current group

```diff
diff --git a/kernel.hip b/kernel.hip
--- a/kernel.hip
+++ b/kernel.hip
@@ -2,14 +2,6 @@
 #include <cstdio>
 #include <cstdint>
 #include <cmath>
-#define MK_PER_PHASE 0
-#define OPT_C1 1
-#define OPT_RES 1
-#define OPT_A1 1
-#define OPT_A3 1
-#define OPT_A2 1
-#define FUSE_CONV 1
-#define RES_BF16 1
 namespace pg8 {
 #define PG8_LAS __attribute__((address_space(3)))
 typedef unsigned short bf16_t;
@@ -166,20 +158,21 @@
 constexpr int CE = 2048, CN = 4 * CE;
 constexpr int NH = 16, HD = 64, NG = 3, QKVC = 9216, AN = 10240;
 constexpr float EPS = 1e-6f, LOG2E = 1.4426950408889634f, QSCALE = 0.125f * LOG2E;
-constexpr int NPHASE = 23;
+constexpr int NPHASE = 18;
 
 constexpr size_t MiB = 1u << 20;
 constexpr size_t WS_CTL = 0, CTL_ZERO_BYTES = 1 * MiB;
 constexpr size_t WS_SSQ = 1 * MiB;
-constexpr size_t WS_W1 = 2 * MiB, WS_W2 = 34 * MiB, WS_W3 = 42 * MiB, WS_W4 = 82 * MiB;
-constexpr size_t WS_LSE = 86 * MiB;
-constexpr size_t WS_BIAS = 89 * MiB;
-constexpr size_t WS_XB = 90 * MiB;
-constexpr size_t WS_CV = 122 * MiB, WS_CG = 186 * MiB;
-constexpr size_t WS_QO = 122 * MiB;
-constexpr size_t WS_K = 218 * MiB, WS_V = 250 * MiB, WS_Y = WS_K;
-constexpr size_t WS_END = 282 * MiB;
-constexpr size_t WS_SIDE = 316 * MiB;
+constexpr size_t WS_W1 = 2 * MiB, WS_W2 = 18 * MiB, WS_W3 = 22 * MiB, WS_W4 = 42 * MiB;
+constexpr size_t WS_LSE = 44 * MiB;
+constexpr size_t WS_BIAS = 47 * MiB;
+constexpr size_t WS_XB = 48 * MiB;
+constexpr size_t WS_QO = 80 * MiB;
+constexpr size_t WS_CG = 112 * MiB;
+constexpr size_t WS_KA = 176 * MiB, WS_VA = 208 * MiB, WS_KB = 240 * MiB, WS_VB = 272 * MiB;
+constexpr size_t WS_Y = WS_KA;
+constexpr size_t WS_SIDE = 304 * MiB;
+constexpr size_t WS_END = 307 * MiB;
 constexpr int CW_TMO = 0, CW_BAR = 4096;
 
 #define GAS __attribute__((address_space(1)))
@@ -603,130 +596,6 @@
 };
 }
 
-namespace naive {
-template <class AL, class BL, class EP>
-__device__ __forceinline__ void gemm_tile(LAS float* sm, int K, int row0, const AL& al, const BL& bl, const EP& ep) {
-    const int tid = threadIdx.x, tx = tid & 15, ty = tid >> 4;
-    LAS float* sA = sm; LAS float* sB = sm + 16 * 132;
-    float acc[4][4];
-#pragma unroll
-    for (int i = 0; i < 4; ++i)
-#pragma unroll
-        for (int j = 0; j < 4; ++j) acc[i][j] = 0.f;
-    for (int k0 = 0; k0 < K; k0 += 16) {
-#pragma unroll
-        for (int i = 0; i < 4; ++i) { const int idx = tid + 512 * i, r = idx >> 4, kk = idx & 15; sA[kk * 132 + r] = al(row0 + r, k0 + kk); }
-#pragma unroll
-        for (int i = 0; i < 2; ++i) { const int idx = tid + 512 * i, kk = idx >> 6, c = idx & 63; sB[kk * 68 + c] = bl(k0 + kk, c); }
-        __syncthreads();
-#pragma unroll
-        for (int kk = 0; kk < 16; ++kk) {
-            float a[4], b[4];
-#pragma unroll
-            for (int i = 0; i < 4; ++i) a[i] = sA[kk * 132 + ty * 4 + i];
-#pragma unroll
-            for (int j = 0; j < 4; ++j) b[j] = sB[kk * 68 + tx + 16 * j];
-#pragma unroll
-            for (int i = 0; i < 4; ++i)
-#pragma unroll
-                for (int j = 0; j < 4; ++j) acc[i][j] = fmaf(a[i], b[j], acc[i][j]);
-        }
-        __syncthreads();
-    }
-#pragma unroll
-    for (int i = 0; i < 4; ++i) ep(row0 + ty * 4 + i, tx, acc[i][0], acc[i][1], acc[i][2], acc[i][3]);
-}
-struct ALbf { const bf16* A; int ld; __device__ __forceinline__ float operator()(int r, int k) const { return bf2f(A[(size_t)r * ld + k]); } };
-__device__ __forceinline__ float red16(float v) { v += __shfl_xor(v, 1); v += __shfl_xor(v, 2); v += __shfl_xor(v, 4); v += __shfl_xor(v, 8); return v; }
-
-struct BLc1 { const float* w; const float* nrm; int ct; __device__ __forceinline__ float operator()(int k, int c) const { return w[(size_t)k * CN + (c >> 4) * CE + ct * 16 + (c & 15)] * nrm[k]; } };
-struct EPc1 { const float* ssq; bf16* V; bf16* G; int ct;
-    __device__ __forceinline__ void operator()(int row, int tx, float a0, float a1, float a2, float a3) const {
-        const float rs = row_rs(ssq, row); const float b = a0 * rs, c = a1 * rs, u = a2 * rs, z = a3 * rs;
-        const int e = ct * 16 + tx; V[(size_t)row * CE + e] = (bf16)f2bf(c * u); G[(size_t)row * CE + e] = (bf16)f2bf(b * z * sigmoidf_(z)); } };
-__device__ __forceinline__ void c1(LAS float* sm, const bf16* xb, const float* ssq, const float* w, const float* nrm, bf16* V, bf16* G, int bid, int nb) {
-    const int nct = CE / 16, ntile = (MROWS / 128) * nct;
-    for (int t = bid; t < ntile; t += nb) { const int rt = t / nct, ct = t % nct; gemm_tile(sm, DM, rt * 128, ALbf{xb, DM}, BLc1{w, nrm, ct}, EPc1{ssq, V, G, ct}); }
-}
-struct BLres { const float* w; int ct; __device__ __forceinline__ float operator()(int k, int c) const { return w[(size_t)k * DM + ct * 64 + c]; } };
-struct EPres { const float* xin; float* xout; bf16* xb; float* ssq; int ct;
-    __device__ __forceinline__ void operator()(int row, int tx, float a0, float a1, float a2, float a3) const {
-        const size_t o = (size_t)row * DM + ct * 64 + tx;
-        const float x0 = xin[o] + a0, x1 = xin[o + 16] + a1, x2 = xin[o + 32] + a2, x3 = xin[o + 48] + a3;
-        xout[o] = x0; xout[o + 16] = x1; xout[o + 32] = x2; xout[o + 48] = x3;
-        xb[o] = (bf16)f2bf(x0); xb[o + 16] = (bf16)f2bf(x1); xb[o + 32] = (bf16)f2bf(x2); xb[o + 48] = (bf16)f2bf(x3);
-        const float ss = red16((x0 * x0 + x1 * x1) + (x2 * x2 + x3 * x3));
-        if (tx == 0) ssq[(size_t)row * 16 + ct] = ss; } };
-__device__ __forceinline__ void resid(LAS float* sm, const bf16* A, int K, const float* w, const float* xin, float* xout, bf16* xb, float* ssq, int bid, int nb) {
-    const int ntile = (MROWS / 128) * 16;
-    for (int t = bid; t < ntile; t += nb) { const int rt = t / 16, ct = t % 16; gemm_tile(sm, K, rt * 128, ALbf{A, K}, BLres{w, ct}, EPres{xin, xout, xb, ssq, ct}); }
-}
-struct BLa1 { const float* w; const float* nrm; int col0; __device__ __forceinline__ float operator()(int k, int c) const { return w[(size_t)k * AN + col0 + c] * nrm[k]; } };
-struct EPa1 { const float* ssq; bf16* dst; const float* gain; float sc; int h;
-    __device__ __forceinline__ void operator()(int row, int tx, float a0, float a1, float a2, float a3) const {
-        const float rs = row_rs(ssq, row); float v0 = a0 * rs, v1 = a1 * rs, v2 = a2 * rs, v3 = a3 * rs;
-        const float ss = red16((v0 * v0 + v1 * v1) + (v2 * v2 + v3 * v3));
-        if (gain) { const float rn = sc / sqrtf(ss * (1.0f / HD) + EPS); v0 *= rn * gain[tx]; v1 *= rn * gain[tx + 16]; v2 *= rn * gain[tx + 32]; v3 *= rn * gain[tx + 48]; }
-        const size_t o = (size_t)row * DM + h * HD + tx;
-        dst[o] = (bf16)f2bf(v0); dst[o + 16] = (bf16)f2bf(v1); dst[o + 32] = (bf16)f2bf(v2); dst[o + 48] = (bf16)f2bf(v3); } };
-__device__ __forceinline__ void a1(LAS float* sm, const bf16* xb, const float* ssq, const float* w, const float* nrm, int g, const float* qg, const float* kg, bf16* Q, bf16* K, bf16* V, int bid, int nb) {
-    const int ntile = (MROWS / 128) * 48;
-    for (int t = bid; t < ntile; t += nb) { const int rt = t / 48, ct = t % 48, which = ct / 16, h = ct % 16;
-        gemm_tile(sm, DM, rt * 128, ALbf{xb, DM}, BLa1{w, nrm, g * 3072 + which * 1024 + h * 64},
-                  EPa1{ssq, which == 0 ? Q : (which == 1 ? K : V), which == 0 ? qg : (which == 1 ? kg : nullptr), which == 0 ? QSCALE : 1.0f, h}); }
-}
-struct EPa3 { const float* ssq; const bf16* O0; const bf16* O1; const bf16* O2; const float* lse; bf16* Y; int h;
-    __device__ __forceinline__ void operator()(int row, int tx, float a0, float a1, float a2, float a3) const {
-        const float rs = row_rs(ssq, row);
-        const float l0 = lse[((size_t)0 * MROWS + row) * 16 + h], l1 = lse[((size_t)1 * MROWS + row) * 16 + h], l2 = lse[((size_t)2 * MROWS + row) * 16 + h];
-        const float mx = fmaxf(l0, fmaxf(l1, l2)); float w0 = exp2f(l0 - mx), w1 = exp2f(l1 - mx), w2 = exp2f(l2 - mx); const float inv = 1.0f / (w0 + w1 + w2); w0 *= inv; w1 *= inv; w2 *= inv;
-        const float zz[4] = {a0 * rs, a1 * rs, a2 * rs, a3 * rs};
-#pragma unroll
-        for (int j = 0; j < 4; ++j) { const size_t o = (size_t)row * DM + h * HD + tx + 16 * j;
-            const float ov = w0 * bf2f(O0[o]) + w1 * bf2f(O1[o]) + w2 * bf2f(O2[o]); Y[o] = (bf16)f2bf(ov * zz[j] * sigmoidf_(zz[j])); } } };
-__device__ __forceinline__ void a3(LAS float* sm, const bf16* xb, const float* ssq, const float* w, const float* nrm, const bf16* O0, const bf16* O1, const bf16* O2, const float* lse, bf16* Y, int bid, int nb) {
-    const int ntile = (MROWS / 128) * 16;
-    for (int t = bid; t < ntile; t += nb) { const int rt = t / 16, h = t % 16; gemm_tile(sm, DM, rt * 128, ALbf{xb, DM}, BLa1{w, nrm, QKVC + h * 64}, EPa3{ssq, O0, O1, O2, lse, Y, h}); }
-}
-__device__ __forceinline__ void a2(bf16* QO, const bf16* K, const bf16* V, const float* biasT  , float* lse  , int dil, int gtid, int gthreads) {
-    for (int idx = gtid; idx < MROWS * NH; idx += gthreads) {
-        const int row = idx >> 4, h = idx & 15, t = row & (SEQ - 1);
-        bf16* qp = QO + (size_t)row * DM + h * HD;
-        float q[64], o[64];
-#pragma unroll
-        for (int c = 0; c < 8; ++c) { const v4u w = *(const v4u*)(qp + 8 * c);
-#pragma unroll
-            for (int i = 0; i < 4; ++i) { q[8 * c + 2 * i] = bflo(w[i]); q[8 * c + 2 * i + 1] = bfhi(w[i]); } }
-#pragma unroll
-        for (int d = 0; d < 64; ++d) o[d] = 0.f;
-        float m = -INFINITY, l = 0.f;
-        for (int j = 0; j <= 128; ++j) {
-            const int tk = t - dil * j; if (tk < 0) break;
-            const size_t ko = (size_t)(row - dil * j) * DM + h * HD;
-            float s = 0.f;
-#pragma unroll
-            for (int c = 0; c < 8; ++c) { const v4u w = *(const v4u*)(K + ko + 8 * c);
-#pragma unroll
-                for (int i = 0; i < 4; ++i) { s = fmaf(q[8 * c + 2 * i], bflo(w[i]), s); s = fmaf(q[8 * c + 2 * i + 1], bfhi(w[i]), s); } }
-            s += biasT[h * 132 + j];
-            const float mn = fmaxf(m, s), f = exp2f(m - mn), p = exp2f(s - mn);
-            l = l * f + p; m = mn;
-#pragma unroll
-            for (int c = 0; c < 8; ++c) { const v4u w = *(const v4u*)(V + ko + 8 * c);
-#pragma unroll
-                for (int i = 0; i < 4; ++i) { o[8 * c + 2 * i] = o[8 * c + 2 * i] * f + p * bflo(w[i]); o[8 * c + 2 * i + 1] = o[8 * c + 2 * i + 1] * f + p * bfhi(w[i]); } }
-        }
-        const float il = 1.0f / l;
-#pragma unroll
-        for (int c = 0; c < 8; ++c) { v4u w;
-#pragma unroll
-            for (int i = 0; i < 4; ++i) w[i] = pk2(o[8 * c + 2 * i] * il, o[8 * c + 2 * i + 1] * il);
-            *(v4u*)(qp + 8 * c) = w; }
-        lse[(size_t)row * 16 + h] = m + log2f(l);
-    }
-}
-}
-
 template <int MODE> __device__ __forceinline__ int wt_dest_row(int n) {
     if (MODE == 1) { const int type = n >> 11, e = n & 2047, pn = e >> 6, el = e & 63; return 256 * pn + 128 * (type >> 1) + 32 * (el >> 4) + 16 * (type & 1) + (el & 15); }
     if (MODE == 3) { const int blk = n >> 10, r = n & 1023, h = r >> 6, d = r & 63; return blk * 1024 + 256 * (h >> 2) + 128 * (d >> 5) + 32 * (h & 3) + (d & 31); }
@@ -753,18 +622,22 @@
     const float *x, *conv_norm, *conv_w_in, *conv_w, *conv_w_out, *attn_norm, *attn_w_in, *q_gain, *k_gain, *attn_w_out, *rel_bias;
     float* out; unsigned char* ws;
 };
-__device__ __forceinline__ void p0_prologue(const Ptrs& P, LAS unsigned char* lds, int vcu, int G, int wave, int lane, int tid) {
+__device__ __forceinline__ void p0_weights(const Ptrs& P, int j, LAS unsigned char* lds, int vcu, int G, int wave, int lane) {
     LAS float* scr = (LAS float*)(lds + wave * 16640);
     const int gw = vcu * 8 + wave, NGW = G * 8;
     bf16* W1 = (bf16*)(P.ws + WS_W1); bf16* W2 = (bf16*)(P.ws + WS_W2); bf16* W3 = (bf16*)(P.ws + WS_W3); bf16* W4 = (bf16*)(P.ws + WS_W4);
     constexpr int I1 = (DM / 64) * (CN / 64), I2 = (CE / 64) * (DM / 64), I3 = (DM / 64) * (AN / 64), I4 = (DM / 64) * (DM / 64), IL = I1 + I2 + I3 + I4;
-    for (int it = gw; it < 2 * IL; it += NGW) {
-        const int j = it / IL; int r = it % IL;
-        if (r < I1) { p0_transpose_item<1>(P.conv_w_in + (size_t)j * DM * CN, DM, CN, P.conv_norm + j * DM, W1 + (size_t)j * CN * DM, scr, r, lane); continue; } r -= I1;
-        if (r < I2) { p0_transpose_item<0>(P.conv_w_out + (size_t)j * CE * DM, CE, DM, nullptr, W2 + (size_t)j * DM * CE, scr, r, lane); continue; } r -= I2;
-        if (r < I3) { p0_transpose_item<3>(P.attn_w_in + (size_t)j * DM * AN, DM, AN, P.attn_norm + j * DM, W3 + (size_t)j * AN * DM, scr, r, lane); continue; } r -= I3;
-        p0_transpose_item<0>(P.attn_w_out + (size_t)j * DM * DM, DM, DM, nullptr, W4 + (size_t)j * DM * DM, scr, r, lane);
-    }
+    for (int it = gw; it < IL; it += NGW) {
+        int r = it;
+        if (r < I1) { p0_transpose_item<1>(P.conv_w_in + (size_t)j * DM * CN, DM, CN, P.conv_norm + j * DM, W1, scr, r, lane); continue; } r -= I1;
+        if (r < I2) { p0_transpose_item<0>(P.conv_w_out + (size_t)j * CE * DM, CE, DM, nullptr, W2, scr, r, lane); continue; } r -= I2;
+        if (r < I3) { p0_transpose_item<3>(P.attn_w_in + (size_t)j * DM * AN, DM, AN, P.attn_norm + j * DM, W3, scr, r, lane); continue; } r -= I3;
+        p0_transpose_item<0>(P.attn_w_out + (size_t)j * DM * DM, DM, DM, nullptr, W4, scr, r, lane);
+    }
+}
+__device__ __forceinline__ void p0_prologue(const Ptrs& P, LAS unsigned char* lds, int vcu, int G, int wave, int lane, int tid) {
+    p0_weights(P, 0, lds, vcu, G, wave, lane);
+    const int gw = vcu * 8 + wave, NGW = G * 8;
     bf16* XB = (bf16*)(P.ws + WS_XB); float* SSQ = (float*)(P.ws + WS_SSQ);
     for (int m = 2 * gw; m < MROWS; m += 2 * NGW) {
         const GAS f32x4* xr = (const GAS f32x4*)(P.x + (size_t)m * DM) + lane;
@@ -786,30 +659,6 @@
         BT[i] = st <= 128 ? P.rel_bias[t5_bucket(st * dil) * (NG * NH) + g * NH + h] * LOG2E : 0.f;
     }
 }
-template <bool WRAP> __device__ __forceinline__ void conv_pass(const bf16* V, const bf16* GY, bf16* OUT, const float* cw  , int gtid, int gthreads) {
-    for (int idx = gtid; idx < MROWS * (CE / 8); idx += gthreads) {
-        const int row = idx / (CE / 8), e0 = (idx % (CE / 8)) * 8, t = row & (SEQ - 1);
-        const size_t o = (size_t)row * CE + e0;
-        const v4u g = *(const v4u*)(GY + o), v2 = *(const v4u*)(V + o);
-        v4u v1 = (v4u){0u, 0u, 0u, 0u}, v0 = (v4u){0u, 0u, 0u, 0u};
-        if (t >= 1) v1 = *(const v4u*)(V + o - CE);
-        if (t >= 2) v0 = *(const v4u*)(V + o - 2 * CE);
-        float w0[8], w1[8], w2[8];
-#pragma unroll
-        for (int c = 0; c < 2; ++c) { const f32x4 a = *(const f32x4*)(cw + e0 + 4 * c), b = *(const f32x4*)(cw + CE + e0 + 4 * c), d = *(const f32x4*)(cw + 2 * CE + e0 + 4 * c);
-#pragma unroll
-            for (int i = 0; i < 4; ++i) { w0[4 * c + i] = a[i]; w1[4 * c + i] = b[i]; w2[4 * c + i] = d[i]; } }
-        float y[8];
-#pragma unroll
-        for (int i = 0; i < 4; ++i) {
-            y[2 * i] = bflo(g[i]) * (w0[2 * i] * bflo(v0[i]) + w1[2 * i] * bflo(v1[i]) + w2[2 * i] * bflo(v2[i]));
-            y[2 * i + 1] = bfhi(g[i]) * (w0[2 * i + 1] * bfhi(v0[i]) + w1[2 * i + 1] * bfhi(v1[i]) + w2[2 * i + 1] * bfhi(v2[i]));
-        }
-        v4u w; w.x = pk2(y[0], y[1]); w.y = pk2(y[2], y[3]); w.z = pk2(y[4], y[5]); w.w = pk2(y[6], y[7]);
-        *(v4u*)(OUT + (WRAP ? (o & (size_t)(16 * 1024 * 1024 - 1)) : o)) = w;
-    }
-}
-
 __device__ __forceinline__ void conv_fixup(bf16* Y, const float* side, const float* cw, int pm, int tid) {
     if ((pm & 15) == 0) return;
     const int ch = 4 * tid;
@@ -967,164 +816,96 @@
 #undef ATT_BAR
 }
 
-#ifndef OPT_C1
-#define OPT_C1 0
-#endif
-#ifndef OPT_RES
-#define OPT_RES 0
-#endif
-#ifndef OPT_A1
-#define OPT_A1 0
-#endif
-#ifndef OPT_A2
-#define OPT_A2 0
-#endif
-#ifndef OPT_A3
-#define OPT_A3 0
-#endif
-#ifndef DUP_A2
-#define DUP_A2 0
-#endif
-#ifndef DUP_A1
-#define DUP_A1 0
-#endif
-#ifndef DUP_C1
-#define DUP_C1 0
-#endif
-#ifndef DUP_A3
-#define DUP_A3 0
-#endif
-#ifndef DUP_P0
-#define DUP_P0 0
-#endif
-#ifndef DUP_C3
-#define DUP_C3 0
-#endif
-#ifndef DUP_C2
-#define DUP_C2 0
+#ifndef PARITY_SPLIT
+#define PARITY_SPLIT 1
 #endif
 #ifndef DUP_BAR
 #define DUP_BAR 0
-#endif
-#ifndef FUSE_CONV
-#define FUSE_CONV 0
-#endif
-#ifndef RES_BF16
-#define RES_BF16 0
-#endif
-#ifndef MK_PER_PHASE
-#define MK_PER_PHASE 1
 #endif
 constexpr int LDS_BYTES = 163840;
 constexpr int XCH_OFF = 131072;
 constexpr int MISC_OFF = 161536;
 struct Args { const float* in[11]; float* out; unsigned char* ws; int ph_lo, ph_hi; };
 
+enum PhaseKind { PK_P0A, PK_P0B, PK_C1, PK_C3, PK_A1, PK_A1A2, PK_A2, PK_A3, PK_A4 };
+struct PhaseDesc { int kind, j, g; };
+__host__ __device__ constexpr PhaseDesc phase_desc(int ph) {
+    if (ph == 0) return {PK_P0A, 0, 0};
+    if (ph == 9) return {PK_P0B, 1, 0};
+    const int j = ph >= 10 ? 1 : 0, s = ph - (j ? 10 : 1);
+    switch (s) {
+        case 0: return {PK_C1, j, 0};
+        case 1: return {PK_C3, j, 0};
+        case 2: return {PK_A1, j, 0};
+        case 3: return {PK_A1A2, j, 0};
+        case 4: return {PK_A1A2, j, 1};
+        case 5: return {PK_A2, j, 2};
+        case 6: return {PK_A3, j, 0};
+        default: return {PK_A4, j, 0};
+    }
+}
+__device__ __forceinline__ size_t kbuf_off(int g) { return g == 1 ? WS_KB : WS_KA; }
+__device__ __forceinline__ size_t vbuf_off(int g) { return g == 1 ? WS_VB : WS_VA; }
+
+template <int J, int G1> __device__ __forceinline__ void run_qkv_gemm(const Args& args, LAS unsigned char* lds, int G, int bx) {
+    unsigned char* ws = args.ws;
+    bf16* XB = (bf16*)(ws + WS_XB); float* SSQ = (float*)(ws + WS_SSQ);
+    bf16* QO = (bf16*)(ws + WS_QO) + (size_t)G1 * MROWS * DM;
+    pg8::Gemm gm{XB, (const bf16*)(ws + WS_W3) + (size_t)G1 * 3072 * DM, MROWS, 3072, DM}; pg8::StaticOrder S; S.init(MROWS, 3072, G, bx);
+    epi::QKV E{SSQ, QO, (bf16*)(ws + kbuf_off(G1)), (bf16*)(ws + vbuf_off(G1)), args.in[7] + (J * NG + G1) * HD, args.in[8] + (J * NG + G1) * HD, lds};
+    pg8::gemm_phase<epi::QKV, pg8::StaticOrder, true, true>(lds, gm, S, E);
+}
+template <int G0> __device__ __forceinline__ void run_attn(const Args& args, LAS unsigned char* lds, int vcu, int G) {
+    unsigned char* ws = args.ws;
+    constexpr int dil = G0 == 0 ? 1 : (G0 == 1 ? 4 : 16);
+    bf16* QO = (bf16*)(ws + WS_QO) + (size_t)G0 * MROWS * DM;
+    attn::phase<dil>(lds, QO, QO, (const bf16*)(ws + kbuf_off(G0)), (const bf16*)(ws + vbuf_off(G0)), (const float*)(ws + WS_BIAS) + G0 * NH * 132, (float*)(ws + WS_LSE) + (size_t)G0 * MROWS * 16, vcu, G);
+}
+
 template <int PH> __device__ __forceinline__ void run_phase(const Args& args, LAS unsigned char* lds) {
+    constexpr PhaseDesc D = phase_desc(PH);
+    constexpr int j = D.j;
     const int tid = threadIdx.x, lane = tid & 63, wave = __builtin_amdgcn_readfirstlane(tid >> 6);
     const int G = gridDim.x, bx = blockIdx.x, vcu = (G % 8 == 0) ? (bx % 8) * (G / 8) + bx / 8 : bx;
     unsigned char* ws = args.ws;
     float* SSQ = (float*)(ws + WS_SSQ); bf16* XB = (bf16*)(ws + WS_XB);
-    LAS float* smf = (LAS float*)lds;
-    const int gtid = vcu * 512 + tid, gthreads = G * 512;
-    (void)lane; (void)wave; (void)smf; (void)gtid; (void)gthreads; (void)SSQ; (void)XB;
-    if constexpr (PH == 0) {
+    (void)lane; (void)wave; (void)SSQ; (void)XB; (void)vcu;
+    if constexpr (D.kind == PK_P0A || D.kind == PK_P0B) {
         Ptrs P;
         P.x = args.in[0]; P.conv_norm = args.in[1]; P.conv_w_in = args.in[2]; P.conv_w = args.in[3]; P.conv_w_out = args.in[4]; P.attn_norm = args.in[5];
         P.attn_w_in = args.in[6]; P.q_gain = args.in[7]; P.k_gain = args.in[8]; P.attn_w_out = args.in[9]; P.rel_bias = args.in[10]; P.out = args.out; P.ws = args.ws;
-#if DUP_P0
-        p0_prologue(P, lds, vcu, G, wave, lane, tid);
+        if constexpr (D.kind == PK_P0A) p0_prologue(P, lds, vcu, G, wave, lane, tid);
+        else p0_weights(P, 1, lds, vcu, G, wave, lane);
+    } else if constexpr (D.kind == PK_C1) {
+        pg8::Gemm g{XB, (const bf16*)(ws + WS_W1), MROWS, CN, DM}; pg8::StaticOrder S; S.init(MROWS, CN, G, bx);
+        epi::ConvFused E{SSQ, (bf16*)(ws + WS_CG), args.in[3] + (size_t)j * 3 * CE, (float*)(ws + WS_SIDE), lds + XCH_OFF};
+        pg8::gemm_phase<epi::ConvFused, pg8::StaticOrder, true, true>(lds, g, S, E);
+    } else if constexpr (D.kind == PK_C3 || D.kind == PK_A4) {
+        constexpr bool C3 = D.kind == PK_C3; constexpr int K = C3 ? CE : DM;
+        const bf16* A = (const bf16*)(ws + (C3 ? WS_CG : WS_Y));
+        pg8::Gemm g{A, (const bf16*)(ws + (C3 ? WS_W2 : WS_W4)), MROWS, DM, K}; pg8::StaticOrder S; S.init(MROWS, DM, G, bx);
+        if constexpr (C3) { pg8::Unit fu; for (int i = 0; S.next(i, fu); ++i) conv_fixup((bf16*)(ws + WS_CG), (const float*)(ws + WS_SIDE), args.in[3] + (size_t)j * 3 * CE, fu.pm, tid);
+            asm volatile("s_waitcnt vmcnt(0)" ::: "memory"); __syncthreads(); }
+        constexpr int RMODE = (j == 0 && C3) ? 0 : ((j == 1 && !C3) ? 2 : 1);
+        epi::ResidB<RMODE> E{args.in[0], args.out, XB, SSQ};
+        pg8::gemm_phase<epi::ResidB<RMODE>, pg8::StaticOrder, false, true>(lds, g, S, E);
+    } else if constexpr (D.kind == PK_A1) {
+        run_qkv_gemm<j, 0>(args, lds, G, bx);
+    } else if constexpr (D.kind == PK_A1A2) {
+#if PARITY_SPLIT
+        const bool attn_first = ((bx >> 3) & 1) != 0;
+#else
+        const bool attn_first = false;
 #endif
-        p0_prologue(P, lds, vcu, G, wave, lane, tid);
-    } else {
-        constexpr int p = PH - 1, j = p / 11, s = p % 11;
-        if constexpr (s == 0) {
-            bf16* CV = (bf16*)(ws + WS_CV); bf16* CG = (bf16*)(ws + WS_CG);
-#if OPT_C1
-            pg8::Gemm g{XB, (const bf16*)(ws + WS_W1) + (size_t)j * CN * DM, MROWS, CN, DM}; pg8::StaticOrder S; S.init(MROWS, CN, G, bx);
-#if FUSE_CONV
-            epi::ConvFused E{SSQ, CG, args.in[3] + (size_t)j * 3 * CE, (float*)(ws + WS_SIDE), lds + XCH_OFF};
-            pg8::gemm_phase<epi::ConvFused, pg8::StaticOrder, true, true>(lds, g, S, E);
-#else
-            epi::ConvIn E{SSQ, CV, CG};
-#if DUP_C1
-            pg8::gemm_phase<epi::ConvIn, pg8::StaticOrder, true, true>(lds, g, S, E);
-#endif
-            pg8::gemm_phase<epi::ConvIn, pg8::StaticOrder, true, true>(lds, g, S, E);
-#endif
-#else
-            naive::c1(smf, XB, SSQ, args.in[2] + (size_t)j * DM * CN, args.in[1] + j * DM, CV, CG, bx, G);
-#endif
-        } else if constexpr (s == 1) {
-#if !(FUSE_CONV && OPT_C1)
-#if DUP_C2
-            conv_pass<true>((const bf16*)(ws + WS_CV), (bf16*)(ws + WS_CG), (bf16*)(ws + WS_END), args.in[3] + (size_t)j * 3 * CE, gtid, gthreads);
-#endif
-            conv_pass<false>((const bf16*)(ws + WS_CV), (bf16*)(ws + WS_CG), (bf16*)(ws + WS_CG), args.in[3] + (size_t)j * 3 * CE, gtid, gthreads);
-#endif
-        } else if constexpr (s == 2 || s == 10) {
-            const bf16* A = (const bf16*)(ws + (s == 2 ? WS_CG : WS_Y)); constexpr int K = s == 2 ? CE : DM;
-            const float* xin = (j == 0 && s == 2) ? args.in[0] : args.out;
-#if OPT_RES
-            pg8::Gemm g{A, (const bf16*)(ws + (s == 2 ? WS_W2 : WS_W4)) + (size_t)j * DM * K, MROWS, DM, K}; pg8::StaticOrder S; S.init(MROWS, DM, G, bx);
-#if FUSE_CONV && OPT_C1 && !defined(NOFIX)
-            if constexpr (s == 2) { pg8::Unit fu; for (int i = 0; S.next(i, fu); ++i) conv_fixup((bf16*)(ws + WS_CG), (const float*)(ws + WS_SIDE), args.in[3] + (size_t)j * 3 * CE, fu.pm, tid);
-                asm volatile("s_waitcnt vmcnt(0)" ::: "memory"); __syncthreads(); }
-#endif
-#if RES_BF16
-            constexpr int RMODE = (j == 0 && s == 2) ? 0 : ((j == 1 && s == 10) ? 2 : 1);
-            epi::ResidB<RMODE> E{xin, args.out, XB, SSQ};
-            pg8::gemm_phase<epi::ResidB<RMODE>, pg8::StaticOrder, false, true>(lds, g, S, E);
-#else
-            epi::Resid E{xin, args.out, XB, SSQ};
-#if DUP_C3
-            if constexpr (j == 0 && s == 2) pg8::gemm_phase<epi::Resid, pg8::StaticOrder, false, true>(lds, g, S, E);
-#endif
-            pg8::gemm_phase<epi::Resid, pg8::StaticOrder, false, true>(lds, g, S, E);
-#endif
-#else
-            naive::resid(smf, A, K, s == 2 ? args.in[4] + (size_t)j * CE * DM : args.in[9] + (size_t)j * DM * DM, xin, args.out, XB, SSQ, bx, G);
-#endif
-        } else if constexpr (s == 9) {
-            const bf16* O0 = (const bf16*)(ws + WS_QO); const bf16* O1 = O0 + (size_t)MROWS * DM; const bf16* O2 = O1 + (size_t)MROWS * DM;
-            float* LSE = (float*)(ws + WS_LSE); bf16* YB = (bf16*)(ws + WS_Y);
-#if OPT_A3
-            pg8::Gemm g{XB, (const bf16*)(ws + WS_W3) + (size_t)j * AN * DM + (size_t)QKVC * DM, MROWS, DM, DM}; pg8::StaticOrder S; S.init(MROWS, DM, G, bx);
-            epi::ZMerge E{SSQ, O0, O1, O2, LSE, YB};
-#if DUP_A3
-            pg8::gemm_phase<epi::ZMerge, pg8::StaticOrder, false, true>(lds, g, S, E);
-#endif
-            pg8::gemm_phase<epi::ZMerge, pg8::StaticOrder, false, true>(lds, g, S, E);
-#else
-            naive::a3(smf, XB, SSQ, args.in[6] + (size_t)j * DM * AN, args.in[5] + j * DM, O0, O1, O2, LSE, YB, bx, G);
-#endif
-        } else {
-            constexpr int g = (s - 3) >> 1; bf16* QO = (bf16*)(ws + WS_QO) + (size_t)g * MROWS * DM;
-            bf16* KB = (bf16*)(ws + WS_K); bf16* VB = (bf16*)(ws + WS_V);
-            if constexpr (((s - 3) & 1) == 0) {
-#if OPT_A1
-                pg8::Gemm gm{XB, (const bf16*)(ws + WS_W3) + (size_t)j * AN * DM + (size_t)g * 3072 * DM, MROWS, 3072, DM}; pg8::StaticOrder S; S.init(MROWS, 3072, G, bx);
-                epi::QKV E{SSQ, QO, KB, VB, args.in[7] + (j * NG + g) * HD, args.in[8] + (j * NG + g) * HD, lds};
-#if DUP_A1
-                pg8::gemm_phase<epi::QKV, pg8::StaticOrder, true, true>(lds, gm, S, E);
-#endif
-                pg8::gemm_phase<epi::QKV, pg8::StaticOrder, true, true>(lds, gm, S, E);
-#else
-                naive::a1(smf, XB, SSQ, args.in[6] + (size_t)j * DM * AN, args.in[5] + j * DM, g, args.in[7] + (j * NG + g) * HD, args.in[8] + (j * NG + g) * HD, QO, KB, VB, bx, G);
-#endif
-            } else {
-                constexpr int dil = g == 0 ? 1 : (g == 1 ? 4 : 16);
-                float* LSE = (float*)(ws + WS_LSE); const float* BT = (const float*)(ws + WS_BIAS);
-#if OPT_A2
-#if DUP_A2
-                attn::phase<dil>(lds, QO, (bf16*)(ws + WS_END), KB, VB, BT + g * NH * 132, LSE + (size_t)g * MROWS * 16, vcu, G);
-#endif
-                attn::phase<dil>(lds, QO, QO, KB, VB, BT + g * NH * 132, LSE + (size_t)g * MROWS * 16, vcu, G);
-#else
-                naive::a2(QO, KB, VB, BT + g * NH * 132, LSE + (size_t)g * MROWS * 16, dil, gtid, gthreads);
-#endif
-            }
-        }
+        if (attn_first) { run_attn<D.g>(args, lds, vcu, G); run_qkv_gemm<j, D.g + 1>(args, lds, G, bx); }
+        else            { run_qkv_gemm<j, D.g + 1>(args, lds, G, bx); run_attn<D.g>(args, lds, vcu, G); }
+    } else if constexpr (D.kind == PK_A2) {
+        run_attn<D.g>(args, lds, vcu, G);
+    } else if constexpr (D.kind == PK_A3) {
+        const bf16* O0 = (const bf16*)(ws + WS_QO); const bf16* O1 = O0 + (size_t)MROWS * DM; const bf16* O2 = O1 + (size_t)MROWS * DM;
+        pg8::Gemm g{XB, (const bf16*)(ws + WS_W3) + (size_t)QKVC * DM, MROWS, DM, DM}; pg8::StaticOrder S; S.init(MROWS, DM, G, bx);
+        epi::ZMerge E{SSQ, O0, O1, O2, (const float*)(ws + WS_LSE), (bf16*)(ws + WS_Y)};
+        pg8::gemm_phase<epi::ZMerge, pg8::StaticOrder, false, true>(lds, g, S, E);
     }
 }
 
@@ -1138,18 +919,12 @@
     XcdBarrier bar; bar.bar = (unsigned*)(ctl + CW_BAR); bar.x = 0; bar.st = nullptr;
     const int lo = args.ph_lo, hi = args.ph_hi;
     if (hi - lo > 1) bar = xcd_barrier_post((unsigned*)(ctl + CW_BAR), MISC + 8);
-#ifdef KEEP_NOP_BAR
-#define PH_NOP(k) 0
+#if DUP_BAR
+#define RUN(k) if (lo <= (k) && (k) < hi) { run_phase<(k)>(args, lds); if ((k) + 1 < hi) { xcd_barrier(bar); xcd_barrier(bar); } }
 #else
-#define PH_NOP(k) (FUSE_CONV && OPT_C1 && (k) > 0 && (((k) - 1) % 11) == 1)
+#define RUN(k) if (lo <= (k) && (k) < hi) { run_phase<(k)>(args, lds); if ((k) + 1 < hi) xcd_barrier(bar); }
 #endif
-#if DUP_BAR
-#define RUN(k) if (lo <= (k) && (k) < hi && !PH_NOP(k)) { run_phase<(k)>(args, lds); if ((k) + 1 < hi) { xcd_barrier(bar); xcd_barrier(bar); } }
-#else
-#define RUN(k) if (lo <= (k) && (k) < hi && !PH_NOP(k)) { run_phase<(k)>(args, lds); if ((k) + 1 < hi) xcd_barrier(bar); }
-#endif
-    RUN(0) RUN(1) RUN(2) RUN(3) RUN(4) RUN(5) RUN(6) RUN(7) RUN(8) RUN(9) RUN(10) RUN(11)
-    RUN(12) RUN(13) RUN(14) RUN(15) RUN(16) RUN(17) RUN(18) RUN(19) RUN(20) RUN(21) RUN(22)
+    RUN(0) RUN(1) RUN(2) RUN(3) RUN(4) RUN(5) RUN(6) RUN(7) RUN(8) RUN(9) RUN(10) RUN(11) RUN(12) RUN(13) RUN(14) RUN(15) RUN(16) RUN(17)
 #undef RUN
 }
 
@@ -1168,9 +943,5 @@
     Args a{};
     for (int i = 0; i < 11; ++i) a.in[i] = (const float*)d_in[i];
     a.out = (float*)d_out; a.ws = (unsigned char*)d_ws;
-#if MK_PER_PHASE
-    for (int ph = 0; ph < NPHASE; ++ph) { a.ph_lo = ph; a.ph_hi = ph + 1; hipLaunchKernelGGL(mk_fwd, dim3(grid), dim3(512), LDS_BYTES, stream, a); }
-#else
     a.ph_lo = 0; a.ph_hi = NPHASE; hipLaunchKernelGGL(mk_fwd, dim3(grid), dim3(512), LDS_BYTES, stream, a);
-#endif
-}
+}
```

Result: no change. 1.608 ms (-1.4%).
